# Performance work log

Measured on AMD Instinct MI355X. Metric: run time of the kernel, lower is better.

Reference implementation:

```python
import jax, jax.numpy as jnp
from jax import lax
import numpy as np

D_MODEL = 1024
BATCH = 2
SEQ = 16384
DEPTH = 2

SB_HEADS = 8
SB_HEAD_DIM = 64
SB_BLOCK = 128
SW_Q_HEADS = 8
SW_KV_HEADS = 2
SW_HEAD_DIM = 64
SW_WINDOW = 128
SW_BLOCK = 128
GDN_HEADS = 4
GDN_HEAD_DIM = 128
GDN_CONV = 4
GDN_CHUNK = 64
D_FF = 2816
FFN_CONV = 3
NORM_EPS = 1e-6

SB_WIDTH = SB_HEADS * SB_HEAD_DIM
SW_Q_WIDTH = SW_Q_HEADS * SW_HEAD_DIM
SW_KV_WIDTH = SW_KV_HEADS * SW_HEAD_DIM
GDN_WIDTH = GDN_HEADS * GDN_HEAD_DIM
IN_SPLITS = (SB_WIDTH, SB_WIDTH, SB_WIDTH,
             SW_Q_WIDTH, SW_KV_WIDTH, SW_KV_WIDTH,
             3 * GDN_WIDTH, GDN_WIDTH, GDN_HEADS, GDN_HEADS,
             D_MODEL, D_MODEL, D_MODEL)
IN_COLS = sum(IN_SPLITS)


def rms_norm(t, gain):
    t32 = t.astype(jnp.float32)
    y = t32 * lax.rsqrt(jnp.mean(t32 * t32, axis=-1, keepdims=True) + NORM_EPS)
    return (y * gain.astype(jnp.float32)).astype(t.dtype)


def l2_norm(t):
    return t * lax.rsqrt(jnp.sum(t * t, axis=-1, keepdims=True) + NORM_EPS)


def split_columns(t, sizes):
    out = []
    start = 0
    for s in sizes:
        out.append(t[..., start:start + s])
        start += s
    return out


def causal_dwconv(t, w):
    k_width = w.shape[0]
    seq = t.shape[1]
    tp = jnp.pad(t, ((0, 0), (k_width - 1, 0), (0, 0)))
    y = w[0] * tp[:, 0:seq]
    for k in range(1, k_width):
        y = y + w[k] * tp[:, k:k + seq]
    return y


def stick_breaking_attention(q, k, v):
    b, s, h, d = q.shape
    n = s // SB_BLOCK
    scale = d ** -0.5

    def blocks(t):
        return t.astype(jnp.float32).reshape(b, n, SB_BLOCK, h, d).transpose(1, 0, 3, 2, 4)

    qb, kb, vb = blocks(q), blocks(k), blocks(v)
    local = jnp.arange(SB_BLOCK)

    def query_block(i):
        qi = qb[i]
        q_pos = i * SB_BLOCK + local

        def key_step(m, carry):
            acc, log_rem = carry
            j = i - m
            kj = lax.dynamic_index_in_dim(kb, j, 0, keepdims=False)
            vj = lax.dynamic_index_in_dim(vb, j, 0, keepdims=False)
            z = jnp.einsum('bhqd,bhkd->bhqk', qi, kj) * scale
            valid = (j * SB_BLOCK + local)[None, :] < q_pos[:, None]
            log_stay = jnp.where(valid, jax.nn.log_sigmoid(-z), 0.0)
            later = lax.cumsum(log_stay, axis=3, reverse=True) - log_stay
            w = jnp.where(valid, jnp.exp(jax.nn.log_sigmoid(z) + later + log_rem[..., None]), 0.0)
            acc = acc + jnp.einsum('bhqk,bhkd->bhqd', w, vj)
            log_rem = log_rem + jnp.sum(log_stay, axis=-1)
            return acc, log_rem

        init = (jnp.zeros((b, h, SB_BLOCK, d), jnp.float32), jnp.zeros((b, h, SB_BLOCK), jnp.float32))
        acc, _ = lax.fori_loop(0, i + 1, key_step, init)
        return acc

    out = lax.map(query_block, jnp.arange(n))
    return out.transpose(1, 0, 3, 2, 4).reshape(b, s, h * d)


def sliding_window_attention(q, k, v, sinks):
    b, s, _, d = q.shape
    n = s // SW_BLOCK
    g = SW_Q_HEADS // SW_KV_HEADS
    qb = q.reshape(b, n, SW_BLOCK, SW_KV_HEADS, g, d)

    def band(t):
        tb = t.reshape(b, n, SW_BLOCK, SW_KV_HEADS, d)
        prev = jnp.pad(tb, ((0, 0), (1, 0), (0, 0), (0, 0), (0, 0)))[:, :-1]
        return jnp.concatenate([prev, tb], axis=2)

    kb, vb = band(k), band(v)
    scores = jnp.einsum('bnqhgd,bnshd->bnhgqs', qb, kb,
                        preferred_element_type=jnp.float32) * (d ** -0.5)
    qi = jnp.arange(SW_BLOCK)[:, None] + SW_BLOCK
    si = jnp.arange(2 * SW_BLOCK)[None, :]
    dist = qi - si
    key_pos = jnp.arange(n)[:, None] * SW_BLOCK - SW_BLOCK + si
    valid = ((dist >= 0) & (dist < SW_WINDOW))[None] & (key_pos >= 0)[:, None, :]
    slopes = jnp.exp2(-8.0 * jnp.arange(1, SW_Q_HEADS + 1, dtype=jnp.float32) / SW_Q_HEADS)
    slopes = slopes.reshape(SW_KV_HEADS, g, 1, 1)
    scores = scores - slopes * dist.astype(jnp.float32)
    scores = jnp.where(valid[None, :, None, None], scores, -jnp.inf)
    sink = jnp.broadcast_to(sinks.astype(jnp.float32).reshape(SW_KV_HEADS, g, 1, 1), scores.shape[:-1] + (1,))
    p = jax.nn.softmax(jnp.concatenate([scores, sink], axis=-1), axis=-1)[..., :-1]
    o = jnp.einsum('bnhgqs,bnshd->bnqhgd', p.astype(v.dtype), vb)
    return o.reshape(b, s, SW_Q_HEADS * d)


def gated_delta_rule(q, k, v, g, beta):
    b, s, h, dk = q.shape
    dv = v.shape[-1]
    c = GDN_CHUNK
    n = s // c

    def chunks(t):
        return t.reshape(b, n, c, h, t.shape[-1]).transpose(1, 0, 3, 2, 4)

    q = chunks(q * (dk ** -0.5))
    k = chunks(k)
    v = chunks(v)
    g = g.reshape(b, n, c, h).transpose(1, 0, 3, 2)
    beta = beta.reshape(b, n, c, h).transpose(1, 0, 3, 2)
    gc = jnp.cumsum(g, axis=-1)
    idx = jnp.arange(c)
    causal = idx[:, None] >= idx[None, :]
    strict = idx[:, None] > idx[None, :]
    decay = jnp.exp(jnp.where(causal, gc[..., :, None] - gc[..., None, :], -jnp.inf))
    k_beta = k * beta[..., None]
    lower = jnp.where(strict, jnp.einsum('nbhid,nbhjd->nbhij', k_beta, k) * decay, 0.0)
    eye = jnp.eye(c, dtype=jnp.float32)
    t_inv = lax.linalg.triangular_solve(lower + eye, jnp.broadcast_to(eye, lower.shape),
                                        left_side=True, lower=True, unit_diagonal=True)
    u = t_inv @ (v * beta[..., None])
    w = t_inv @ (k_beta * jnp.exp(gc)[..., None])
    a_intra = jnp.where(causal, jnp.einsum('nbhid,nbhjd->nbhij', q, k) * decay, 0.0)
    q_dec = q * jnp.exp(gc)[..., None]
    k_dec = k * jnp.exp(gc[..., -1:] - gc)[..., None]
    g_last = jnp.exp(gc[..., -1])

    def step(state, xs):
        u_i, w_i, q_i, k_i, a_i, gl = xs
        v_new = u_i - w_i @ state
        o = q_i @ state + a_i @ v_new
        state = state * gl[..., None, None] + jnp.swapaxes(k_i, -1, -2) @ v_new
        return state, o

    state0 = jnp.zeros((b, h, dk, dv), jnp.float32)
    _, o = lax.scan(step, state0, (u, w, q_dec, k_dec, a_intra, g_last))
    return o.transpose(1, 0, 3, 2, 4).reshape(b, s, h, dv)


def setup_inputs(seed: int = 0) -> dict:
    key = jax.random.key(seed)
    ks = jax.random.split(key, 20)
    f32 = jnp.float32

    def gain(k, width):
        return 1.0 + 0.05 * jax.random.normal(k, (DEPTH, width), f32)

    dt = jnp.exp(jax.random.uniform(ks[6], (DEPTH, GDN_HEADS), f32, np.log(1e-3), np.log(1e-1)))
    return {
        'x': jax.random.normal(ks[0], (BATCH, SEQ, D_MODEL), f32),
        'ln_mix_pre': gain(ks[1], D_MODEL),
        'w_in': jax.random.normal(ks[2], (DEPTH, D_MODEL, IN_COLS), f32) * D_MODEL ** -0.5,
        'sw_sinks': 0.5 * jax.random.normal(ks[3], (DEPTH, SW_Q_HEADS), f32),
        'gdn_conv': jax.random.normal(ks[4], (DEPTH, GDN_CONV, 3 * GDN_WIDTH), f32) * GDN_CONV ** -0.5,
        'gdn_a_log': jnp.log(jax.random.uniform(ks[5], (DEPTH, GDN_HEADS), f32, 1.0, 16.0)),
        'gdn_dt_bias': jnp.log(jnp.expm1(dt)),
        'gdn_norm': gain(ks[7], GDN_HEAD_DIM),
        'w_branch_a': jax.random.normal(ks[8], (DEPTH, SB_WIDTH, D_MODEL), f32) * SB_WIDTH ** -0.5,
        'w_branch_b': jax.random.normal(ks[9], (DEPTH, SW_Q_WIDTH, D_MODEL), f32) * SW_Q_WIDTH ** -0.5,
        'w_branch_c': jax.random.normal(ks[10], (DEPTH, GDN_WIDTH, D_MODEL), f32) * GDN_WIDTH ** -0.5,
        'w_out': jax.random.normal(ks[11], (DEPTH, D_MODEL, D_MODEL), f32) * D_MODEL ** -0.5,
        'ln_mix_post': gain(ks[12], D_MODEL),
        'ln_ffn_pre': gain(ks[13], D_MODEL),
        'w_up': jax.random.normal(ks[14], (DEPTH, D_MODEL, 2 * D_FF), f32) * D_MODEL ** -0.5,
        'ffn_conv': jax.random.normal(ks[15], (DEPTH, FFN_CONV, 2 * D_FF), f32) * FFN_CONV ** -0.5,
        'w_down': jax.random.normal(ks[16], (DEPTH, D_FF, D_MODEL), f32) * D_FF ** -0.5,
        'ln_ffn_post': gain(ks[17], D_MODEL),
    }


def reference(x, ln_mix_pre, w_in, sw_sinks, gdn_conv, gdn_a_log, gdn_dt_bias, gdn_norm,
              w_branch_a, w_branch_b, w_branch_c, w_out, ln_mix_post, ln_ffn_pre, w_up,
              ffn_conv, w_down, ln_ffn_post):
    b, s, _ = x.shape
    for layer in range(DEPTH):
        h = rms_norm(x, ln_mix_pre[layer])
        proj = h @ w_in[layer]
        (a_q, a_k, a_v, b_q, b_k, b_v, c_qkv, c_z, c_a, c_b,
         gate_a, gate_b, gate_c) = split_columns(proj, IN_SPLITS)

        y_a = stick_breaking_attention(a_q.reshape(b, s, SB_HEADS, SB_HEAD_DIM),
                                       a_k.reshape(b, s, SB_HEADS, SB_HEAD_DIM),
                                       a_v.reshape(b, s, SB_HEADS, SB_HEAD_DIM)).astype(x.dtype)

        y_b = sliding_window_attention(b_q.reshape(b, s, SW_Q_HEADS, SW_HEAD_DIM),
                                       b_k.reshape(b, s, SW_KV_HEADS, SW_HEAD_DIM),
                                       b_v.reshape(b, s, SW_KV_HEADS, SW_HEAD_DIM),
                                       sw_sinks[layer]).astype(x.dtype)

        qkv = jax.nn.silu(causal_dwconv(c_qkv, gdn_conv[layer]))
        c_q, c_k, c_v = split_columns(qkv.astype(jnp.float32), (GDN_WIDTH, GDN_WIDTH, GDN_WIDTH))
        c_q = l2_norm(c_q.reshape(b, s, GDN_HEADS, GDN_HEAD_DIM))
        c_k = l2_norm(c_k.reshape(b, s, GDN_HEADS, GDN_HEAD_DIM))
        c_v = c_v.reshape(b, s, GDN_HEADS, GDN_HEAD_DIM)
        log_decay = -jnp.exp(gdn_a_log[layer].astype(jnp.float32)) * jax.nn.softplus(
            c_a.astype(jnp.float32) + gdn_dt_bias[layer].astype(jnp.float32))
        beta = jax.nn.sigmoid(c_b.astype(jnp.float32))
        o_c = gated_delta_rule(c_q, c_k, c_v, log_decay, beta)
        y_c = (rms_norm(o_c, gdn_norm[layer]) *
               jax.nn.silu(c_z.astype(jnp.float32).reshape(b, s, GDN_HEADS, GDN_HEAD_DIM)))
        y_c = y_c.reshape(b, s, GDN_WIDTH).astype(x.dtype)

        merged = (jax.nn.sigmoid(gate_a) * (y_a @ w_branch_a[layer])
                  + jax.nn.sigmoid(gate_b) * (y_b @ w_branch_b[layer])
                  + jax.nn.sigmoid(gate_c) * (y_c @ w_branch_c[layer]))
        x = x + rms_norm(merged @ w_out[layer], ln_mix_post[layer])

        h = rms_norm(x, ln_ffn_pre[layer])
        hid = causal_dwconv(h @ w_up[layer], ffn_conv[layer])
        f_gate, f_up = hid[..., :D_FF], hid[..., D_FF:]
        f = (jax.nn.gelu(f_gate, approximate=True) * f_up) @ w_down[layer]
        x = x + rms_norm(f, ln_ffn_post[layer])
    return x
```

## Files before the change

### kernel.hip

```cpp
#include <hip/hip_runtime.h>
#include <hip/hip_bf16.h>
#include <hip/hip_cooperative_groups.h>
#include <cstdio>
namespace cg = cooperative_groups;

#ifndef MULTI_LAUNCH
#define MULTI_LAUNCH 0
#endif

typedef unsigned short u16;
using bf16x8 = __attribute__((ext_vector_type(8))) short;
using f32x16 = __attribute__((ext_vector_type(16))) float;
using v4u = __attribute__((ext_vector_type(4))) unsigned;
using v2u = __attribute__((ext_vector_type(2))) unsigned;

constexpr int SEQ = 16384;
constexpr int NB = 2;
constexpr int TT = NB * SEQ;
constexpr int DM = 1024;
constexpr int INC = 7432;
constexpr int PC = 4352;
constexpr int DFF = 2816;
constexpr int DEPTH = 2;
constexpr int C_AQ = 0, C_AK = 512, C_AV = 1024, C_BQ = 1536, C_BK = 2048, C_BV = 2176, C_CQ = 2304, C_CK = 2816,
              C_CV = 3328, C_CZ = 3840;
constexpr long W_IN = 0;
constexpr long W_GATE = W_IN + 4352L * 1024;
constexpr long W_BR = W_GATE + 3072L * 1024;
constexpr long W_OUT = W_BR + 3L * 1024 * 512;
constexpr long W_UP = W_OUT + 1024L * 1024;
constexpr long W_DOWN = W_UP + 5632L * 1024;
constexpr long W_LAYER = W_DOWN + 1024L * 2816;
constexpr size_t OFF_WT = 0;
constexpr size_t OFF_G = OFF_WT + (size_t)W_LAYER * 2;
constexpr size_t OFF_BETA = OFF_G + (size_t)TT * 4 * 4;
constexpr size_t OFF_CNT = OFF_BETA + (size_t)TT * 4 * 4;
constexpr size_t OFF_GL = OFF_CNT + 4096;
constexpr size_t OFF_H = OFF_GL + 8192;
constexpr size_t OFF_R = OFF_H + (size_t)TT * DM * 2;
constexpr size_t OFF_M = OFF_R + (size_t)TT * PC * 2;
constexpr size_t OFF_SIGC = OFF_M + (size_t)TT * DM * 2;
constexpr size_t WS_NEED = OFF_SIGC + (size_t)TT * DM * 2;
static_assert(WS_NEED <= ((size_t)512 << 20), "workspace budget");
constexpr size_t OFF_ACT = OFF_R;
constexpr size_t OFF_OUTF = OFF_R;
constexpr size_t OFF_OUTF2 = OFF_R + (size_t)TT * DFF * 2;
static_assert(OFF_OUTF2 + (size_t)TT * DM * 4 <= WS_NEED, "ws layout");

constexpr int SMEM_BYTES = 73728;
constexpr int LDT = 72;
constexpr int LDC = 132;

struct Params {
  const float* x; const float* ln_mix_pre; const float* w_in; const float* sw_sinks; const float* gdn_conv;
  const float* gdn_a_log; const float* gdn_dt_bias; const float* gdn_norm; const float* w_br[3]; const float* w_out;
  const float* ln_mix_post; const float* ln_ffn_pre; const float* w_up; const float* ffn_conv; const float* w_down;
  const float* ln_ffn_post; float* out; unsigned char* ws;
};

__shared__ __attribute__((aligned(16))) unsigned char smem_raw[SMEM_BYTES];

__device__ __forceinline__ int tid_op() { int t = threadIdx.x; asm volatile("" : "+v"(t)); return t; }
__device__ __forceinline__ int bid_op() { int b = blockIdx.x; asm volatile("" : "+s"(b)); return b; }
__device__ __forceinline__ float bf2f(u16 h) { return __uint_as_float(((unsigned)h) << 16); }
__device__ __forceinline__ u16 f2bf(float f) { return __builtin_bit_cast(u16, (__bf16)f); }
typedef __bf16 bf16v2 __attribute__((ext_vector_type(2)));
__device__ __forceinline__ unsigned pack2(float a, float b) {
  const bf16v2 v = {(__bf16)a, (__bf16)b};
  return __builtin_bit_cast(unsigned, v);
}
__device__ __forceinline__ float lo16(unsigned w) { return __uint_as_float(w << 16); }
__device__ __forceinline__ float hi16(unsigned w) { return __uint_as_float(w & 0xffff0000u); }
__device__ __forceinline__ float wave_sum(float v) {
#pragma unroll
  for (int m = 32; m >= 1; m >>= 1) v += __shfl_xor(v, m);
  return v;
}
__device__ __forceinline__ void lds_barrier() { asm volatile("s_waitcnt lgkmcnt(0)\n\ts_barrier" ::: "memory"); }
__device__ __forceinline__ float sigmoidf_(float x) { return 1.f / (1.f + __expf(-x)); }
__device__ __forceinline__ float softplusf_(float x) { return fmaxf(x, 0.f) + __logf(1.f + __expf(-fabsf(x))); }

__device__ __forceinline__ void transpose_job(const Params& p, int job) {
  const int layer = job / 4608;
  int r = job % 4608;
  const float* src; long ld; int K; long dsto; int col0; int nt, kt;
  u16* wt = (u16*)(p.ws + OFF_WT);
  if (r < 1088) { K = 1024; nt = r / 16; kt = r % 16; src = p.w_in + (long)layer * DM * INC; ld = INC; col0 = nt * 64; dsto = W_IN; }
  else if (r < 1856) { r -= 1088; K = 1024; nt = r / 16; kt = r % 16; src = p.w_in + (long)layer * DM * INC; ld = INC; col0 = 4360 + nt * 64; dsto = W_GATE; }
  else if (r < 2240) { r -= 1856; const int br = r / 128; r %= 128; K = 512; nt = r / 8; kt = r % 8; src = (br == 0 ? p.w_br[0] : (br == 1 ? p.w_br[1] : p.w_br[2])) + (long)layer * 512 * 1024; ld = 1024; col0 = nt * 64; dsto = W_BR + (long)br * 1024 * 512; }
  else if (r < 2496) { r -= 2240; K = 1024; nt = r / 16; kt = r % 16; src = p.w_out + (long)layer * 1024 * 1024; ld = 1024; col0 = nt * 64; dsto = W_OUT; }
  else if (r < 3904) { r -= 2496; K = 1024; nt = r / 16; kt = r % 16; src = p.w_up + (long)layer * 1024 * 5632; ld = 5632; col0 = (nt & 1) * DFF + (nt >> 1) * 64; dsto = W_UP; }
  else { r -= 3904; K = 2816; nt = r / 44; kt = r % 44; src = p.w_down + (long)layer * 2816 * 1024; ld = 1024; col0 = nt * 64; dsto = W_DOWN; }
  float* tile = (float*)smem_raw;
  const int tid = tid_op();
  __syncthreads();
  {
    const int tx = tid & 63, ty = tid >> 6;
    const float* s = src + (long)(kt * 64) * ld + col0 + tx;
#pragma unroll 4
    for (int kk = ty; kk < 64; kk += 4) tile[kk * 65 + tx] = s[(long)kk * ld];
  }
  __syncthreads();
  {
    const int c2 = tid & 31, r0 = tid >> 5;
    unsigned* d = (unsigned*)(wt + dsto + (long)(nt * 64) * K + kt * 64);
#pragma unroll
    for (int i = 0; i < 8; ++i) {
      const int rr = r0 + 8 * i;
      d[((long)rr * K) / 2 + c2] = pack2(tile[(2 * c2) * 65 + rr], tile[(2 * c2 + 1) * 65 + rr]);
    }
  }
}

__device__ __forceinline__ void rownorm_phase(const Params& p, int mode, const u16* upd, const float* gpost, const float* gpre, int abl) {
  const int tid = tid_op(), lane = tid & 63, wid = tid >> 6;
  float* sW = (float*)smem_raw;
  __syncthreads();
  if (abl >= 0) {
    const float* w = p.w_in + (long)abl * DM * INC + 4352;
    for (int k = tid; k < 1024; k += 256) {
      const float4 a = *(const float4*)(w + (long)k * INC);
      const float4 b = *(const float4*)(w + (long)k * INC + 4);
      sW[0 * 1024 + k] = a.x; sW[1 * 1024 + k] = a.y; sW[2 * 1024 + k] = a.z; sW[3 * 1024 + k] = a.w;
      sW[4 * 1024 + k] = b.x; sW[5 * 1024 + k] = b.y; sW[6 * 1024 + k] = b.z; sW[7 * 1024 + k] = b.w;
    }
  }
  __syncthreads();
  u16* H = (u16*)(p.ws + OFF_H);
  float* G = (float*)(p.ws + OFF_G);
  float* BT = (float*)(p.ws + OFF_BETA);
  for (int row = bid_op() * 4 + wid; row < TT; row += gridDim.x * 4) {
    float4 xv[4];
    if (mode == 0) {
#pragma unroll
      for (int i = 0; i < 4; ++i) xv[i] = *(const float4*)(p.x + (long)row * DM + lane * 4 + 256 * i);
    } else {
      float4 u[4];
      float ss = 0.f;
#pragma unroll
      for (int i = 0; i < 4; ++i) {
        const uint2 ub_ = *(const uint2*)(upd + (long)row * DM + lane * 4 + 256 * i);
        u[i] = make_float4(lo16(ub_.x), hi16(ub_.x), lo16(ub_.y), hi16(ub_.y));
        ss += u[i].x * u[i].x + u[i].y * u[i].y + u[i].z * u[i].z + u[i].w * u[i].w;
      }
      ss = wave_sum(ss);
      const float rs = rsqrtf(ss * (1.f / 1024.f) + 1e-6f);
#pragma unroll
      for (int i = 0; i < 4; ++i) {
        const float4 o = *(const float4*)(p.out + (long)row * DM + lane * 4 + 256 * i);
        const float4 g = *(const float4*)(gpost + lane * 4 + 256 * i);
        xv[i].x = o.x + u[i].x * rs * g.x; xv[i].y = o.y + u[i].y * rs * g.y;
        xv[i].z = o.z + u[i].z * rs * g.z; xv[i].w = o.w + u[i].w * rs * g.w;
      }
    }
#pragma unroll
    for (int i = 0; i < 4; ++i) *(float4*)(p.out + (long)row * DM + lane * 4 + 256 * i) = xv[i];
    if (gpre) {
      float ss = 0.f;
#pragma unroll
      for (int i = 0; i < 4; ++i) ss += xv[i].x * xv[i].x + xv[i].y * xv[i].y + xv[i].z * xv[i].z + xv[i].w * xv[i].w;
      ss = wave_sum(ss);
      const float rs = rsqrtf(ss * (1.f / 1024.f) + 1e-6f);
      float4 hv[4];
#pragma unroll
      for (int i = 0; i < 4; ++i) {
        const float4 g = *(const float4*)(gpre + lane * 4 + 256 * i);
        hv[i].x = xv[i].x * rs * g.x; hv[i].y = xv[i].y * rs * g.y; hv[i].z = xv[i].z * rs * g.z; hv[i].w = xv[i].w * rs * g.w;
        uint2 pk; pk.x = pack2(hv[i].x, hv[i].y); pk.y = pack2(hv[i].z, hv[i].w);
        *(uint2*)(H + (long)row * DM + lane * 4 + 256 * i) = pk;
      }
      if (abl >= 0) {
        float pj[8];
#pragma unroll
        for (int j = 0; j < 8; ++j) {
          float a = 0.f;
#pragma unroll
          for (int i = 0; i < 4; ++i) {
            const float4 w = *(const float4*)(sW + j * 1024 + lane * 4 + 256 * i);
            a += hv[i].x * w.x + hv[i].y * w.y + hv[i].z * w.z + hv[i].w * w.w;
          }
          pj[j] = wave_sum(a);
        }
        if (lane == 0) {
#pragma unroll
          for (int j = 0; j < 4; ++j) {
            const float A = __expf(p.gdn_a_log[abl * 4 + j]);
            G[(long)row * 4 + j] = -A * softplusf_(pj[j] + p.gdn_dt_bias[abl * 4 + j]);
            BT[(long)row * 4 + j] = sigmoidf_(pj[4 + j]);
          }
        }
      }
    }
  }
}

template <int NJ, bool MASK = false>
__device__ __forceinline__ void gemm_core(const u16* __restrict__ A, long lda, int grow0, int row_lo, int row_hi,
                                          const u16* __restrict__ Bt, long ldb, int K, f32x16 (&acc)[2][NJ]) {
  const int tid = tid_op(), lane = tid & 63, wid = tid >> 6, wm = wid >> 1, wn = wid & 1;
  u16* sA = (u16*)smem_raw;
  u16* sB = sA + 2 * 128 * LDT;
  const int srow = tid >> 3, sc = (tid & 7) * 8;
  v4u ra0[4], rb0[2 * NJ], ra1[4], rb1[2 * NJ], ra2[4], rb2[2 * NJ], ra3[4], rb3[2 * NJ];
  const u16* bp = Bt + (long)srow * ldb + sc;
  const u16* apr[4];
  bool av[4];
#pragma unroll
  for (int i = 0; i < 4; ++i) {
    const int gr = grow0 + srow + 32 * i;
    av[i] = (gr >= row_lo) && (gr < row_hi);
    apr[i] = A + (long)min(max(gr, row_lo), row_hi - 1) * lda + sc;
  }
  const int nk = K / 64;
  const v4u zero4 = {0u, 0u, 0u, 0u};
#define G_LOAD(RA, RB, KT)                                                                              \
  {                                                                                                     \
    const int k0_ = (KT) * 64;                                                                          \
    _Pragma("unroll") for (int i = 0; i < 4; ++i) RA[i] = *(const v4u*)(apr[i] + k0_);                   \
    _Pragma("unroll") for (int i = 0; i < 2 * NJ; ++i) RB[i] = *(const v4u*)(bp + (long)(32 * i) * ldb + k0_);           \
  }
#define G_STORE(RA, RB, BUF)                                                                            \
  {                                                                                                     \
    u16* dA_ = sA + (BUF) * 128 * LDT;                                                                  \
    u16* dB_ = sB + (BUF) * 128 * LDT;                                                                  \
    _Pragma("unroll") for (int i = 0; i < 4; ++i) *(v4u*)(dA_ + (srow + 32 * i) * LDT + sc) = av[i] ? RA[i] : zero4; \
    _Pragma("unroll") for (int i = 0; i < 2 * NJ; ++i) *(v4u*)(dB_ + (srow + 32 * i) * LDT + sc) = RB[i]; \
  }
#define G_FRAGS(ST, KS)                                                                                 \
  {                                                                                                     \
    _Pragma("unroll") for (int i = 0; i < 2; ++i) af[ST][i] = *(const bf16x8*)(cA + i * 32 * LDT + (KS) * 16); \
    _Pragma("unroll") for (int j = 0; j < NJ; ++j) bfr[ST][j] = *(const bf16x8*)(cB + j * 32 * LDT + (KS) * 16); \
  }
#define G_COMPUTE(BUF, RA, RB, DOST, LA, LB, LKT, NEXT)                                                 \
  {                                                                                                     \
    const u16* cA = sA + (BUF) * 128 * LDT + (wm * 64 + fr) * LDT + fh;                                 \
    const u16* cB = sB + (BUF) * 128 * LDT + (wn * 32 * NJ + fr) * LDT + fh;                            \
    const u16* nA = sA + ((BUF) ^ 1) * 128 * LDT + (wm * 64 + fr) * LDT + fh;                           \
    const u16* nB = sB + ((BUF) ^ 1) * 128 * LDT + (wn * 32 * NJ + fr) * LDT + fh;                      \
    u16* dA_ = sA + ((BUF) ^ 1) * 128 * LDT + srow * LDT + sc;                                          \
    u16* dB_ = sB + ((BUF) ^ 1) * 128 * LDT + srow * LDT + sc;                                          \
    const bool dost_ = (DOST);                                                                          \
    const bool next_ = (NEXT);                                                                          \
    const int lk0_ = (LKT) * 64;                                                                        \
    constexpr int NMF = 2 * NJ, NFR = 2 + NJ, NE = 4 + 2 * NJ;                                          \
    _Pragma("unroll") for (int ks = 0; ks < 4; ++ks) {                                                  \
                  \
      if (ks == 3) lds_barrier();                                                                       \
      _Pragma("unroll") for (int m = 0; m < NMF; ++m) {                                                 \
        const int t_ = ks * NMF + m;                                                                    \
        if (ks < 3) {                                                                                   \
          _Pragma("unroll") for (int f = 0; f < NFR; ++f)                                               \
            if ((f * NMF) / NFR == m) {                                                                 \
              if (f < 2) af[(ks + 1) & 1][f] = *(const bf16x8*)(cA + f * 32 * LDT + (ks + 1) * 16);     \
              else bfr[(ks + 1) & 1][f - 2] = *(const bf16x8*)(cB + (f - 2) * 32 * LDT + (ks + 1) * 16); \
            }                                                                                           \
        } else if (next_) {                                                                             \
          _Pragma("unroll") for (int f = 0; f < NFR; ++f)                                               \
            if ((f * NMF) / NFR == m) {                                                                 \
              if (f < 2) af[0][f] = *(const bf16x8*)(nA + f * 32 * LDT);                                \
              else bfr[0][f - 2] = *(const bf16x8*)(nB + (f - 2) * 32 * LDT);                           \
            }                                                                                           \
        }                                                                                               \
        _Pragma("unroll") for (int e = 0; e < NE; ++e) {                                                \
          if ((e * 4 * NMF) / NE == t_) {                                                               \
            if (e < 4) LA[e] = *(const v4u*)(apr[e] + lk0_);                                            \
            else LB[e - 4] = *(const v4u*)(bp + (long)(32 * (e - 4)) * ldb + lk0_);                     \
          }                                                                                             \
          if (dost_ && (e * 3 * NMF) / NE == t_) {                                                      \
            if (e < 4) *(v4u*)(dA_ + 32 * e * LDT) = (!MASK || av[e]) ? RA[e] : zero4;                  \
            else *(v4u*)(dB_ + 32 * (e - 4) * LDT) = RB[e - 4];                                         \
          }                                                                                             \
        }                                                                                               \
        __builtin_amdgcn_sched_barrier(0);                                                              \
        acc[m / NJ][m % NJ] = __builtin_amdgcn_mfma_f32_32x32x16_bf16(af[ks & 1][m / NJ], bfr[ks & 1][m % NJ], \
                                                                       acc[m / NJ][m % NJ], 0, 0, 0);   \
        __builtin_amdgcn_sched_barrier(0);                                                              \
      }                                                                                                 \
    }                                                                                                   \
  }
  __syncthreads();
  G_LOAD(ra0, rb0, 0);
  G_LOAD(ra1, rb1, 1);
  G_LOAD(ra2, rb2, 2);
  G_STORE(ra0, rb0, 0);
  __syncthreads();
  const int fr = lane & 31, fh = (lane >> 5) * 8;
  bf16x8 af[2][2], bfr[2][NJ];
#pragma unroll
  for (int i = 0; i < 2; ++i) af[0][i] = *(const bf16x8*)(sA + (wm * 64 + fr + i * 32) * LDT + fh);
#pragma unroll
  for (int j = 0; j < NJ; ++j) bfr[0][j] = *(const bf16x8*)(sB + (wn * 32 * NJ + fr + j * 32) * LDT + fh);
  for (int kt = 0; kt < nk; kt += 4) {
    G_COMPUTE(0, ra1, rb1, true, ra3, rb3, min(kt + 3, nk - 1), true);
    G_COMPUTE(1, ra2, rb2, true, ra0, rb0, min(kt + 4, nk - 1), true);
    G_COMPUTE(0, ra3, rb3, true, ra1, rb1, min(kt + 5, nk - 1), true);
    G_COMPUTE(1, ra0, rb0, kt + 4 < nk, ra2, rb2, min(kt + 6, nk - 1), kt + 4 < nk);
  }
#undef G_LOAD
#undef G_STORE
#undef G_COMPUTE
#undef G_FRAGS
}


template <int NJ>
__device__ __forceinline__ void gemm_glds(const u16* __restrict__ A, long lda, int grow0, const u16* __restrict__ Bt,
                                          long ldb, int K, f32x16 (&acc)[2][NJ]) {
  const int tid = tid_op(), lane = tid & 63, wid = tid >> 6, wm = wid >> 1, wn = wid & 1;
  const int fr = lane & 31, h = lane >> 5;
  unsigned char* sm = smem_raw;
  constexpr int STG = 32768, BOFF = 16384;
  const int lrow = tid >> 3, lcp = tid & 7, lsw = (lrow >> 1) & 7;
  const u16* ag = A + (long)(grow0 + lrow) * lda + ((lcp ^ lsw) * 8);
  const u16* bg = Bt + (long)lrow * ldb + ((lcp ^ lsw) * 8);
  const int nk = K / 64;
  const int fsw = (fr >> 1) & 7;
  int foff[4];
#pragma unroll
  for (int ks = 0; ks < 4; ++ks) foff[ks] = ((2 * ks + h) ^ fsw) * 16;
  const unsigned char* fA = sm + (wm * 64 + fr) * 128;
  const unsigned char* fB = sm + BOFF + (wn * 32 * NJ + fr) * 128;
#define L_ISSUE_A(STAGE, KT, I) \
  __builtin_amdgcn_global_load_lds((const unsigned*)(ag + (long)(32 * (I)) * lda + (KT) * 64), \
                                   (__attribute__((address_space(3))) unsigned*)(sm + (STAGE) * STG + (I) * 4096 + tid * 16), 16, 0, 0)
#define L_ISSUE_B(STAGE, KT, I) \
  __builtin_amdgcn_global_load_lds((const unsigned*)(bg + (long)(32 * (I)) * ldb + (KT) * 64), \
                                   (__attribute__((address_space(3))) unsigned*)(sm + (STAGE) * STG + BOFF + (I) * 4096 + tid * 16), 16, 0, 0)
#define L_FRAGS(ST, STAGE, KS)                                                                          \
  {                                                                                                     \
    _Pragma("unroll") for (int i = 0; i < 2; ++i)                                                       \
      af[ST][i] = *(const bf16x8*)(fA + (STAGE) * STG + i * 32 * 128 + foff[KS]);                       \
    _Pragma("unroll") for (int j = 0; j < NJ; ++j)                                                      \
      bfr[ST][j] = *(const bf16x8*)(fB + (STAGE) * STG + j * 32 * 128 + foff[KS]);                      \
  }
  lds_barrier();
#pragma unroll
  for (int i = 0; i < 4; ++i) L_ISSUE_A(0, 0, i);
#pragma unroll
  for (int i = 0; i < 2 * NJ; ++i) L_ISSUE_B(0, 0, i);
#pragma unroll
  for (int i = 0; i < 4; ++i) L_ISSUE_A(1, 1, i);
#pragma unroll
  for (int i = 0; i < 2 * NJ; ++i) L_ISSUE_B(1, 1, i);
  if (NJ == 2) asm volatile("s_waitcnt vmcnt(8)" ::: "memory");
  else asm volatile("s_waitcnt vmcnt(6)" ::: "memory");
  lds_barrier();
  bf16x8 af[2][2], bfr[2][NJ];
  L_FRAGS(0, 0, 0);
  constexpr int NMF = 2 * NJ, NFR = 2 + NJ, NE = 4 + 2 * NJ;
#define L_TILE(STAGE, KT)                                                                               \
  {                                                                                                     \
    const bool next_ = (KT) + 1 < nk;                                                                   \
    const bool load2_ = (KT) + 2 < nk;                                                                  \
    _Pragma("unroll") for (int ks = 0; ks < 4; ++ks) {                                                  \
      if (ks == 3) {                                                                                    \
        asm volatile("s_waitcnt vmcnt(0)" ::: "memory");     \
        lds_barrier();                                                                                  \
      }                                                                                                 \
      _Pragma("unroll") for (int m = 0; m < NMF; ++m) {                                                 \
        if (ks < 3) {                                                                                   \
          _Pragma("unroll") for (int f = 0; f < NFR; ++f)                                               \
            if ((f * NMF) / NFR == m) {                                                                 \
              if (f < 2) af[(ks + 1) & 1][f] = *(const bf16x8*)(fA + (STAGE) * STG + f * 32 * 128 + foff[(ks + 1) & 3]); \
              else bfr[(ks + 1) & 1][f - 2] = *(const bf16x8*)(fB + (STAGE) * STG + (f - 2) * 32 * 128 + foff[(ks + 1) & 3]); \
            }                                                                                           \
        } else {                                                                                        \
          if (next_) {                                                                                  \
            _Pragma("unroll") for (int f = 0; f < NFR; ++f)                                             \
              if ((f * NMF) / NFR == m) {                                                               \
                if (f < 2) af[0][f] = *(const bf16x8*)(fA + ((STAGE) ^ 1) * STG + f * 32 * 128 + foff[0]); \
                else bfr[0][f - 2] = *(const bf16x8*)(fB + ((STAGE) ^ 1) * STG + (f - 2) * 32 * 128 + foff[0]); \
              }                                                                                         \
          }                                                                                             \
          if (load2_) {                                                                                 \
            _Pragma("unroll") for (int e = 0; e < NE; ++e)                                              \
              if ((e * NMF) / NE == m) {                                                                \
                if (e < 4) L_ISSUE_A(STAGE, (KT) + 2, e);                                               \
                else L_ISSUE_B(STAGE, (KT) + 2, e - 4);                                                 \
              }                                                                                         \
          }                                                                                             \
        }                                                                                               \
        __builtin_amdgcn_sched_barrier(0);                                                              \
        acc[m / NJ][m % NJ] = __builtin_amdgcn_mfma_f32_32x32x16_bf16(af[ks & 1][m / NJ], bfr[ks & 1][m % NJ], \
                                                                       acc[m / NJ][m % NJ], 0, 0, 0);   \
        __builtin_amdgcn_sched_barrier(0);                                                              \
      }                                                                                                 \
    }                                                                                                   \
  }
  for (int kt = 0; kt < nk; kt += 2) {
    L_TILE(0, kt);
    L_TILE(1, kt + 1);
  }
#undef L_ISSUE_A
#undef L_ISSUE_B
#undef L_FRAGS
#undef L_TILE
}


template <int OFF>
__device__ __forceinline__ bf16x8 lds_rd128(unsigned addr) {
  bf16x8 r;
  asm volatile("ds_read_b128 %0, %1 offset:%2" : "=v"(r) : "v"(addr), "n"(OFF));
  return r;
}
template <int N>
__device__ __forceinline__ void lgk_wait() { asm volatile("s_waitcnt lgkmcnt(%0)" ::"n"(N)); }

__device__ __forceinline__ void gemm_glds2(const u16* __restrict__ A, long lda, int grow0, const u16* __restrict__ Bt,
                                           long ldb, int K, f32x16 (&acc)[2][2]) {
  const int tid = tid_op(), lane = tid & 63, wid = tid >> 6, wm = wid >> 1, wn = wid & 1;
  const int fr = lane & 31, h = lane >> 5;
  unsigned char* sm = smem_raw;
  constexpr int STG = 32768, BOFF = 16384;
  const int lrow = tid >> 3, lcp = tid & 7, lsw = (lrow >> 1) & 7;
  const u16* ag = A + (long)(grow0 + lrow) * lda + ((lcp ^ lsw) * 8);
  const u16* bg = Bt + (long)lrow * ldb + ((lcp ^ lsw) * 8);
  const int nk = K / 64;
  const int fsw = (fr >> 1) & 7;
  const unsigned lbase = (unsigned)(unsigned long long)(__attribute__((address_space(3))) unsigned char*)smem_raw;
  unsigned aA[4], aB[4];
#pragma unroll
  for (int ks = 0; ks < 4; ++ks) {
    const unsigned fo = ((2 * ks + h) ^ fsw) * 16;
    aA[ks] = lbase + (wm * 64 + fr) * 128 + fo;
    aB[ks] = lbase + BOFF + (wn * 64 + fr) * 128 + fo;
  }
#define L_ISSUE_A(STAGE, KT, I) \
  __builtin_amdgcn_global_load_lds((const unsigned*)(ag + (long)(32 * (I)) * lda + (KT) * 64), \
                                   (__attribute__((address_space(3))) unsigned*)(sm + (STAGE) * STG + (I) * 4096 + tid * 16), 16, 0, 0)
#define L_ISSUE_B(STAGE, KT, I) \
  __builtin_amdgcn_global_load_lds((const unsigned*)(bg + (long)(32 * (I)) * ldb + (KT) * 64), \
                                   (__attribute__((address_space(3))) unsigned*)(sm + (STAGE) * STG + BOFF + (I) * 4096 + tid * 16), 16, 0, 0)
#define MF(I, J, AF, BF) acc[I][J] = __builtin_amdgcn_mfma_f32_32x32x16_bf16(AF, BF, acc[I][J], 0, 0, 0)
#define SB0 __builtin_amdgcn_sched_barrier(0)
  lds_barrier();
#pragma unroll
  for (int i = 0; i < 4; ++i) L_ISSUE_A(0, 0, i);
#pragma unroll
  for (int i = 0; i < 4; ++i) L_ISSUE_B(0, 0, i);
#pragma unroll
  for (int i = 0; i < 4; ++i) L_ISSUE_A(1, 1, i);
#pragma unroll
  for (int i = 0; i < 4; ++i) L_ISSUE_B(1, 1, i);
  asm volatile("s_waitcnt vmcnt(8)" ::: "memory");
  lds_barrier();
  bf16x8 a0[2], b0[2], a1[2], b1[2];
  a0[0] = lds_rd128<0>(aA[0]); a0[1] = lds_rd128<4096>(aA[0]);
  b0[0] = lds_rd128<0>(aB[0]); b0[1] = lds_rd128<4096>(aB[0]);
#define KSTEP(SOFF, KSN, CA, CB, NA, NB)                                      \
  SB0; NA[0] = lds_rd128<SOFF>(aA[KSN]);          lgk_wait<1>(); SB0; MF(0, 0, CA[0], CB[0]); \
  SB0; NA[1] = lds_rd128<SOFF + 4096>(aA[KSN]);   lgk_wait<2>(); SB0; MF(0, 1, CA[0], CB[1]); \
  SB0; NB[0] = lds_rd128<SOFF>(aB[KSN]);          lgk_wait<3>(); SB0; MF(1, 0, CA[1], CB[0]); \
  SB0; NB[1] = lds_rd128<SOFF + 4096>(aB[KSN]);   lgk_wait<4>(); SB0; MF(1, 1, CA[1], CB[1]); SB0;
#define KLAST(STAGE, NOFF, KT)                                                                          \
  asm volatile("s_waitcnt vmcnt(0)" ::: "memory");                                                      \
  lds_barrier();                                                                                        \
  SB0; if (next_) a0[0] = lds_rd128<NOFF>(aA[0]);                                                       \
  if (load2_) { L_ISSUE_A(STAGE, (KT) + 2, 0); L_ISSUE_A(STAGE, (KT) + 2, 1); }                         \
  SB0; MF(0, 0, a1[0], b1[0]);                                                                          \
  SB0; if (next_) a0[1] = lds_rd128<NOFF + 4096>(aA[0]);                                                \
  if (load2_) { L_ISSUE_A(STAGE, (KT) + 2, 2); L_ISSUE_A(STAGE, (KT) + 2, 3); }                         \
  SB0; MF(0, 1, a1[0], b1[1]);                                                                          \
  SB0; if (next_) b0[0] = lds_rd128<NOFF>(aB[0]);                                                       \
  if (load2_) { L_ISSUE_B(STAGE, (KT) + 2, 0); L_ISSUE_B(STAGE, (KT) + 2, 1); }                         \
  SB0; MF(1, 0, a1[1], b1[0]);                                                                          \
  SB0; if (next_) b0[1] = lds_rd128<NOFF + 4096>(aB[0]);                                                \
  if (load2_) { L_ISSUE_B(STAGE, (KT) + 2, 2); L_ISSUE_B(STAGE, (KT) + 2, 3); }                         \
  SB0; MF(1, 1, a1[1], b1[1]); SB0;
  for (int kt = 0; kt < nk; kt += 2) {
    {
      const bool next_ = true, load2_ = kt + 2 < nk;
      KSTEP(0, 1, a0, b0, a1, b1)
      KSTEP(0, 2, a1, b1, a0, b0)
      KSTEP(0, 3, a0, b0, a1, b1)
      KLAST(0, 32768, kt)
    }
    {
      const bool next_ = kt + 2 < nk, load2_ = kt + 3 < nk;
      KSTEP(32768, 1, a0, b0, a1, b1)
      KSTEP(32768, 2, a1, b1, a0, b0)
      KSTEP(32768, 3, a0, b0, a1, b1)
      KLAST(1, 0, kt + 1)
    }
  }
  lgk_wait<0>();
#undef L_ISSUE_A
#undef L_ISSUE_B
#undef MF
#undef SB0
#undef KSTEP
#undef KLAST
}

template <int NJ>
__device__ __forceinline__ void acc_zero(f32x16 (&acc)[2][NJ]) {
#pragma unroll
  for (int i = 0; i < 2; ++i)
#pragma unroll
    for (int j = 0; j < NJ; ++j)
#pragma unroll
      for (int r = 0; r < 16; ++r) acc[i][j][r] = 0.f;
}

template <int NJ>
__device__ __forceinline__ void acc_to_lds(const f32x16 (&acc)[2][NJ]) {
  const int tid = tid_op(), lane = tid & 63, wid = tid >> 6, wm = wid >> 1, wn = wid & 1;
  float* sC = (float*)smem_raw;
#pragma unroll
  for (int i = 0; i < 2; ++i)
#pragma unroll
    for (int j = 0; j < NJ; ++j)
#pragma unroll
      for (int r = 0; r < 16; ++r) {
        const int row = wm * 64 + i * 32 + (r & 3) + 8 * (r >> 2) + 4 * (lane >> 5);
        const int col = wn * 32 * NJ + j * 32 + (lane & 31);
        sC[row * LDC + col] = acc[i][j][r];
      }
  __syncthreads();
}

template <int NCOL>
__device__ __forceinline__ void store_bf16_tile(u16* C, long ldc) {
  const float* sC = (const float*)smem_raw;
  const int tid = tid_op();
  constexpr int TPR = NCOL / 8;
  constexpr int RPI = 256 / TPR;
  const int r0 = tid / TPR, c = (tid % TPR) * 8;
#pragma unroll
  for (int i = 0; i < 128 / RPI; ++i) {
    const int r = r0 + RPI * i;
    const float4 a = *(const float4*)(sC + r * LDC + c);
    const float4 b = *(const float4*)(sC + r * LDC + c + 4);
    uint4 o; o.x = pack2(a.x, a.y); o.y = pack2(a.z, a.w); o.z = pack2(b.x, b.y); o.w = pack2(b.z, b.w);
    *(uint4*)(C + (long)r * ldc + c) = o;
  }
}
__device__ __forceinline__ void store_f32_tile(float* C, long ldc) {
  const float* sC = (const float*)smem_raw;
  const int tid = tid_op();
  const int r0 = tid >> 5, c = (tid & 31) * 4;
#pragma unroll 4
  for (int i = 0; i < 16; ++i) {
    const int r = r0 + 8 * i;
    *(float4*)(C + (long)r * ldc + c) = *(const float4*)(sC + r * LDC + c);
  }
}

__device__ __forceinline__ int xcd_linear(int k) {
  const int G = gridDim.x, bid = bid_op();
  return k * G + (bid & 7) * (G >> 3) + (bid >> 3);
}
__device__ __forceinline__ void tile_mn(int L, int Mt, int Nt, int& m, int& n) {
  const int band = L / (8 * Nt), rem = L - band * 8 * Nt;
  const int R = min(8, Mt - 8 * band);
  n = rem / R;
  m = 8 * band + (rem - n * R);
}

__device__ __forceinline__ void phase_inproj(const Params& p, int layer) {
  const u16* H = (const u16*)(p.ws + OFF_H);
  const u16* W = (const u16*)(p.ws + OFF_WT) + W_IN;
  u16* P = (u16*)(p.ws + OFF_R);
  const int tid = tid_op(), lane = tid & 63, wid = tid >> 6;
  constexpr int N_PLAIN = 256 * 22, N_CONV = 264 * 12;
  for (int kk = 0;; ++kk) {
    const int id = xcd_linear(kk);
    if (kk * (int)gridDim.x >= N_PLAIN + N_CONV) break;
    if (id >= N_PLAIN + N_CONV) continue;
    f32x16 acc[2][2];
    acc_zero<2>(acc);
    if (id < N_PLAIN) {
      int m, nn;
      tile_mn(id, 256, 22, m, nn);
      const int ncol = nn < 18 ? nn * 128 : 3840 + (nn - 18) * 128;
      gemm_glds2(H, DM, m * 128, W + (long)ncol * DM, DM, DM, acc);
      acc_to_lds<2>(acc);
      store_bf16_tile<128>(P + (long)(m * 128) * PC + ncol, PC);
    } else {
      int mt, nt;
      tile_mn(id - N_PLAIN, 264, 12, mt, nt);
      const int b = mt / 132, tt = mt % 132;
      const int grow0 = b * SEQ + 125 * tt - 3;
      const int row_lo = b * SEQ, row_hi = (b + 1) * SEQ;
      const int ncol = C_CQ + nt * 128;
      if (grow0 >= row_lo && grow0 + 128 <= row_hi) gemm_glds2(H, DM, grow0, W + (long)ncol * DM, DM, DM, acc);
      else gemm_core<2, true>(H, DM, grow0, row_lo, row_hi, W + (long)ncol * DM, DM, DM, acc);
      acc_to_lds<2>(acc);
      const float* sC = (const float*)smem_raw;
      const float* cw = p.gdn_conv + (long)layer * 4 * 1536 + nt * 128 + 2 * lane;
      const float2 w0 = *(const float2*)(cw), w1 = *(const float2*)(cw + 1536), w2 = *(const float2*)(cw + 2 * 1536),
                   w3 = *(const float2*)(cw + 3 * 1536);
      const int rs = 3 + 32 * wid, re = min(rs + 32, 128);
      float2 x0 = *(const float2*)(sC + (rs - 3) * LDC + 2 * lane);
      float2 x1 = *(const float2*)(sC + (rs - 2) * LDC + 2 * lane);
      float2 x2 = *(const float2*)(sC + (rs - 1) * LDC + 2 * lane);
      for (int r = rs; r < re; ++r) {
        const float2 x3 = *(const float2*)(sC + r * LDC + 2 * lane);
        float ya = w0.x * x0.x + w1.x * x1.x + w2.x * x2.x + w3.x * x3.x;
        float yb = w0.y * x0.y + w1.y * x1.y + w2.y * x2.y + w3.y * x3.y;
        ya = ya * sigmoidf_(ya);
        yb = yb * sigmoidf_(yb);
        if (nt < 8) {
          const float ss = wave_sum(ya * ya + yb * yb);
          const float sc = rsqrtf(ss + 1e-6f);
          ya *= sc; yb *= sc;
        }
        const int gr = grow0 + r;
        if (gr < row_hi) *(unsigned*)(P + (long)gr * PC + ncol + 2 * lane) = pack2(ya, yb);
        x0 = x1; x1 = x2; x2 = x3;
      }
    }
  }
}

__device__ __forceinline__ void merge_tile(const Params& p, int m, int nq, int mode) {
  const u16* H = (const u16*)(p.ws + OFF_H);
  const u16* WL = (const u16*)(p.ws + OFF_WT);
  u16* P = (u16*)(p.ws + OFF_R);
  u16* SIGC = (u16*)(p.ws + OFF_SIGC);
  const int n0 = nq * 64;
  const int tid = tid_op();
  const int r0 = tid >> 3, c = (tid & 7) * 8;
  u16* part = P + (long)(m * 128) * PC + C_AK + n0;
  u16* sigp = SIGC + (long)(m * 128) * DM + n0;
  if (mode == 1) {
    f32x16 mg[2][1];
    acc_zero<1>(mg);
#pragma unroll 1
    for (int br = 0; br < 2; ++br) {
      f32x16 ga[2][1];
      acc_zero<1>(ga);
      gemm_core<1>(H, DM, m * 128, 0, TT, WL + W_GATE + (long)(br * 1024 + n0) * DM, DM, DM, ga);
#pragma unroll
      for (int i = 0; i < 2; ++i)
#pragma unroll
        for (int r = 0; r < 16; ++r) ga[i][0][r] = sigmoidf_(ga[i][0][r]);
      f32x16 ba[2][1];
      acc_zero<1>(ba);
      const int ycol = br == 0 ? C_AQ : C_BQ;
      gemm_core<1>(P + ycol, PC, m * 128, 0, TT, WL + W_BR + (long)br * 1024 * 512 + (long)n0 * 512, 512, 512, ba);
#pragma unroll
      for (int i = 0; i < 2; ++i)
#pragma unroll
        for (int r = 0; r < 16; ++r) mg[i][0][r] += ga[i][0][r] * ba[i][0][r];
    }
    acc_to_lds<1>(mg);
    store_bf16_tile<64>(part, PC);
    f32x16 gc[2][1];
    acc_zero<1>(gc);
    gemm_core<1>(H, DM, m * 128, 0, TT, WL + W_GATE + (long)(2 * 1024 + n0) * DM, DM, DM, gc);
#pragma unroll
    for (int i = 0; i < 2; ++i)
#pragma unroll
      for (int r = 0; r < 16; ++r) gc[i][0][r] = sigmoidf_(gc[i][0][r]);
    acc_to_lds<1>(gc);
    store_bf16_tile<64>(sigp, DM);
  } else {
    f32x16 ba[2][1];
    acc_zero<1>(ba);
    gemm_core<1>(P + C_CZ, PC, m * 128, 0, TT, WL + W_BR + 2L * 1024 * 512 + (long)n0 * 512, 512, 512, ba);
    acc_to_lds<1>(ba);
    const float* sC = (const float*)smem_raw;
    u16* outp = (u16*)(p.ws + OFF_M) + (long)(m * 128) * DM + n0;
#pragma unroll
    for (int i = 0; i < 4; ++i) {
      const int r = r0 + 32 * i;
      float4 x = *(const float4*)(sC + r * LDC + c);
      float4 y = *(const float4*)(sC + r * LDC + c + 4);
      const uint4 v = *(const uint4*)(part + (long)r * PC + c);
      const uint4 g = *(const uint4*)(sigp + (long)r * DM + c);
      x.x = lo16(v.x) + lo16(g.x) * x.x; x.y = hi16(v.x) + hi16(g.x) * x.y;
      x.z = lo16(v.y) + lo16(g.y) * x.z; x.w = hi16(v.y) + hi16(g.y) * x.w;
      y.x = lo16(v.z) + lo16(g.z) * y.x; y.y = hi16(v.z) + hi16(g.z) * y.y;
      y.z = lo16(v.w) + lo16(g.w) * y.z; y.w = hi16(v.w) + hi16(g.w) * y.w;
      uint4 o; o.x = pack2(x.x, x.y); o.y = pack2(x.z, x.w); o.z = pack2(y.x, y.y); o.w = pack2(y.z, y.w);
      *(uint4*)(outp + (long)r * DM + c) = o;
    }
  }
}

__device__ __forceinline__ void phase_merge(const Params& p, int layer) {
  (void)layer;
  for (int kk = 0;; ++kk) {
    const int id = xcd_linear(kk);
    if (kk * (int)gridDim.x >= 256 * 16) break;
    if (id >= 256 * 16) continue;
    int m, nq;
    tile_mn(id, 256, 16, m, nq);
    merge_tile(p, m, nq, 2);
  }
}

__device__ __forceinline__ void phase_gemm_f32(const u16* A, long lda, const u16* Wt, int K, u16* C) {
  for (int kk = 0;; ++kk) {
    const int id = xcd_linear(kk);
    if (kk * (int)gridDim.x >= 256 * 8) break;
    if (id >= 256 * 8) continue;
    int m, nq;
    tile_mn(id, 256, 8, m, nq);
    const int n0 = nq * 128;
    f32x16 acc[2][2];
    acc_zero<2>(acc);
    gemm_glds2(A, lda, m * 128, Wt + (long)n0 * K, K, K, acc);
    acc_to_lds<2>(acc);
    store_bf16_tile<128>(C + (long)(m * 128) * DM + n0, DM);
  }
}

__device__ __forceinline__ void phase_up(const Params& p, int layer) {
  const u16* H = (const u16*)(p.ws + OFF_H);
  const u16* W = (const u16*)(p.ws + OFF_WT) + W_UP;
  u16* ACT = (u16*)(p.ws + OFF_ACT);
  const int tid = tid_op();
  for (int kk = 0;; ++kk) {
    const int id = xcd_linear(kk);
    if (kk * (int)gridDim.x >= 262 * 44) break;
    if (id >= 262 * 44) continue;
    int mt, nb;
    tile_mn(id, 262, 44, mt, nb);
    const int b = mt / 131, tt = mt % 131;
    const int grow0 = b * SEQ + 126 * tt - 2;
    const int row_lo = b * SEQ, row_hi = (b + 1) * SEQ;
    f32x16 acc[2][2];
    acc_zero<2>(acc);
    if (grow0 >= row_lo && grow0 + 128 <= row_hi) gemm_glds2(H, DM, grow0, W + (long)(nb * 128) * DM, DM, DM, acc);
    else gemm_core<2, true>(H, DM, grow0, row_lo, row_hi, W + (long)(nb * 128) * DM, DM, DM, acc);
    acc_to_lds<2>(acc);
    const float* sC = (const float*)smem_raw;
    const int c = tid & 63, rg = tid >> 6;
    const float* fc = p.ffn_conv + (long)layer * 3 * 5632 + nb * 64 + c;
    const float g0 = fc[0], g1 = fc[5632], g2 = fc[2 * 5632];
    const float u0 = fc[DFF], u1 = fc[5632 + DFF], u2 = fc[2 * 5632 + DFF];
    const int rs = 2 + 32 * rg, re = min(rs + 32, 128);
    float ga = sC[(rs - 2) * LDC + c], gb = sC[(rs - 1) * LDC + c];
    float ua = sC[(rs - 2) * LDC + 64 + c], ub = sC[(rs - 1) * LDC + 64 + c];
    for (int r = rs; r < re; ++r) {
      const float gc = sC[r * LDC + c], uc = sC[r * LDC + 64 + c];
      const float fg = g0 * ga + g1 * gb + g2 * gc;
      const float fu = u0 * ua + u1 * ub + u2 * uc;
      const float t = 0.7978845608028654f * (fg + 0.044715f * fg * fg * fg);
      const float ge = fg / (1.f + __expf(-2.f * t));
      const int gr = grow0 + r;
      if (gr < row_hi) ACT[(long)gr * DFF + nb * 64 + c] = f2bf(ge * fu);
      ga = gb; gb = gc; ua = ub; ub = uc;
    }
  }
}

__device__ __forceinline__ bf16x8 pack8(const f32x16& v, int s) {
  typedef unsigned u32x4_ __attribute__((ext_vector_type(4)));
  u32x4_ r;
#pragma unroll
  for (int j = 0; j < 4; ++j) r[j] = pack2(v[8 * s + 2 * j], v[8 * s + 2 * j + 1]);
  return __builtin_bit_cast(bf16x8, r);
}
constexpr int ATT_LK = 72, ATT_LV = 136;
#define ATT_LOAD(KT, COLK, COLV)                                                            \
  {                                                                                         \
    const u16* kp_ = P + (rb + (long)(KT) * 128 + key_l) * PC + 32 * dq;                    \
    _Pragma("unroll") for (int i = 0; i < 4; ++i) {                                         \
      pk[i] = *(const v4u*)(kp_ + (COLK) + 8 * i);                                          \
      pv[i] = *(const v4u*)(kp_ + (COLV) + 8 * i);                                          \
    }                                                                                       \
  }
#define ATT_STORE()                                                                         \
  {                                                                                         \
    _Pragma("unroll") for (int i = 0; i < 4; ++i) *(v4u*)(sK + key_l * ATT_LK + 32 * dq + 8 * i) = pk[i]; \
    const int kpos_ = (key_l & ~12) | (((key_l >> 2) & 1) << 3) | (((key_l >> 3) & 1) << 2); \
    _Pragma("unroll") for (int i = 0; i < 4; ++i) {                                         \
      _Pragma("unroll") for (int e = 0; e < 4; ++e) {                                       \
        const unsigned w_ = pv[i][e];                                                       \
        sVT[(32 * dq + 8 * i + 2 * e) * ATT_LV + kpos_] = (u16)(w_ & 0xffffu);              \
        sVT[(32 * dq + 8 * i + 2 * e + 1) * ATT_LV + kpos_] = (u16)(w_ >> 16);              \
      }                                                                                     \
    }                                                                                       \
  }

__device__ __forceinline__ void sb_item(u16* P, int b, int hh, int qb) {
  const int tid = tid_op(), lane = tid & 63, wid = tid >> 6, fr = lane & 31, h5 = lane >> 5;
  u16* sK = (u16*)smem_raw;
  u16* sVT = sK + 128 * ATT_LK;
  const long rb = (long)b * SEQ;
  const int tq = qb * 128 + 32 * wid + fr;
  const float THR2 = -150.1f;
  bf16x8 qf[4];
  {
    const u16* qp = P + (rb + tq) * PC + C_AQ + hh * 64 + 8 * h5;
#pragma unroll
    for (int ks = 0; ks < 4; ++ks) qf[ks] = *(const bf16x8*)(qp + 16 * ks);
  }
  f32x16 oacc[2];
#pragma unroll
  for (int dt = 0; dt < 2; ++dt)
#pragma unroll
    for (int r = 0; r < 16; ++r) oacc[dt][r] = 0.f;
  float lrem = 0.f;
  const float qs = 0.125f * 1.4426950408889634f;
  const int key_l = tid & 127, dq = tid >> 7;
  v4u pk[4], pv[4];
  ATT_LOAD(qb, C_AK + hh * 64, C_AV + hh * 64);
  for (int kt = qb; kt >= 0; --kt) {
    __syncthreads();
    ATT_STORE();
    if (kt > 0) ATT_LOAD(kt - 1, C_AK + hh * 64, C_AV + hh * 64);
    __syncthreads();
    const bool diag = (kt == qb);
    if (__any(lrem > THR2)) {
#pragma unroll 1
      for (int st = diag ? wid : 3; st >= 0; --st) {
        f32x16 s;
#pragma unroll
        for (int r = 0; r < 16; ++r) s[r] = 0.f;
#pragma unroll
        for (int ks = 0; ks < 4; ++ks) {
          const bf16x8 a = *(const bf16x8*)(sK + (32 * st + fr) * ATT_LK + 16 * ks + 8 * h5);
          s = __builtin_amdgcn_mfma_f32_32x32x16_bf16(a, qf[ks], s, 0, 0, 0);
        }
        const bool mask_tile = diag && (st == wid);
        const int kbase = kt * 128 + 32 * st + 4 * h5;
        float ls[16];
#pragma unroll
        for (int r = 0; r < 16; ++r) {
          const float z = s[r] * qs;
          const float e = __builtin_amdgcn_exp2f(-fabsf(z));
          const float sp = fmaxf(z, 0.f) + __builtin_amdgcn_logf(1.f + e);
          const bool valid = !mask_tile || (kbase + 8 * (r >> 2) + (r & 3) < tq);
          ls[r] = valid ? -sp : 0.f;
          s[r] = valid ? z - sp : -INFINITY;
        }
        float G[4], Pg[4];
#pragma unroll
        for (int g = 0; g < 4; ++g) {
          G[g] = (ls[4 * g] + ls[4 * g + 1]) + (ls[4 * g + 2] + ls[4 * g + 3]);
          Pg[g] = __shfl_xor(G[g], 32);
        }
        const float T3 = G[3] + Pg[3], T2 = G[2] + Pg[2], T1 = G[1] + Pg[1], T0 = G[0] + Pg[0];
        float ab[4];
        ab[3] = lrem;
        ab[2] = lrem + T3;
        ab[1] = ab[2] + T2;
        ab[0] = ab[1] + T1;
        const float lnew = ab[0] + T0;
#pragma unroll
        for (int g = 0; g < 4; ++g) {
          float run = ab[g] + (h5 == 0 ? Pg[g] : 0.f);
#pragma unroll
          for (int e = 3; e >= 0; --e) {
            const float la = s[4 * g + e];
            s[4 * g + e] = __builtin_amdgcn_exp2f(la + run);
            run += ls[4 * g + e];
          }
        }
        lrem = lnew;
        const bf16x8 vb0 = pack8(s, 0), vb1 = pack8(s, 1);
#pragma unroll
        for (int dt = 0; dt < 2; ++dt) {
          const bf16x8 a0 = *(const bf16x8*)(sVT + (32 * dt + fr) * ATT_LV + 32 * st + 8 * h5);
          const bf16x8 a1 = *(const bf16x8*)(sVT + (32 * dt + fr) * ATT_LV + 32 * st + 16 + 8 * h5);
          oacc[dt] = __builtin_amdgcn_mfma_f32_32x32x16_bf16(a0, vb0, oacc[dt], 0, 0, 0);
          oacc[dt] = __builtin_amdgcn_mfma_f32_32x32x16_bf16(a1, vb1, oacc[dt], 0, 0, 0);
        }
      }
    }
    if (!__syncthreads_or(lrem > THR2)) break;
  }
  {
    u16* op = P + (rb + tq) * PC + C_AQ + hh * 64 + 4 * h5;
#pragma unroll
    for (int dt = 0; dt < 2; ++dt)
#pragma unroll
      for (int g = 0; g < 4; ++g) {
        uint2 o; o.x = pack2(oacc[dt][4 * g], oacc[dt][4 * g + 1]); o.y = pack2(oacc[dt][4 * g + 2], oacc[dt][4 * g + 3]);
        *(uint2*)(op + 32 * dt + 8 * g) = o;
      }
  }
}

__device__ __forceinline__ void swa_item(const Params& p, int layer, u16* P, int b, int qb, int hq) {
  const int tid = tid_op(), lane = tid & 63, wid = tid >> 6, fr = lane & 31, h5 = lane >> 5;
  u16* sK = (u16*)smem_raw;
  u16* sVT = sK + 128 * ATT_LK;
  const long rb = (long)b * SEQ;
  const int tq = qb * 128 + 32 * wid + fr;
  const int kvh = hq >> 2;
  const float L2E = 1.4426950408889634f;
  const float qs = 0.125f * L2E;
  const float slope2 = exp2f(-(float)(hq + 1)) * L2E;
  bf16x8 qf[4];
  u16* qp = P + (rb + tq) * PC + C_BQ + hq * 64;
#pragma unroll
  for (int ks = 0; ks < 4; ++ks) qf[ks] = *(const bf16x8*)(qp + 8 * h5 + 16 * ks);
  f32x16 oacc[2];
#pragma unroll
  for (int dt = 0; dt < 2; ++dt)
#pragma unroll
    for (int r = 0; r < 16; ++r) oacc[dt][r] = 0.f;
  float m = p.sw_sinks[layer * 8 + hq] * L2E;
  float l = (h5 == 0) ? 1.f : 0.f;
  const int key_l = tid & 127, dq = tid >> 7;
  v4u pk[4], pv[4];
  ATT_LOAD(qb, C_BK + kvh * 64, C_BV + kvh * 64);
  for (int kt = qb; kt >= 0 && kt >= qb - 1; --kt) {
    __syncthreads();
    ATT_STORE();
    if (kt == qb && kt > 0) ATT_LOAD(kt - 1, C_BK + kvh * 64, C_BV + kvh * 64);
    __syncthreads();
    const bool diag = (kt == qb);
    const int st_hi = diag ? wid : 3, st_lo = diag ? 0 : wid;
#pragma unroll 1
    for (int st = st_hi; st >= st_lo; --st) {
      f32x16 s;
#pragma unroll
      for (int r = 0; r < 16; ++r) s[r] = 0.f;
#pragma unroll
      for (int ks = 0; ks < 4; ++ks) {
        const bf16x8 a = *(const bf16x8*)(sK + (32 * st + fr) * ATT_LK + 16 * ks + 8 * h5);
        s = __builtin_amdgcn_mfma_f32_32x32x16_bf16(a, qf[ks], s, 0, 0, 0);
      }
      const int kbase = kt * 128 + 32 * st + 4 * h5;
      float mx = m;
#pragma unroll
      for (int r = 0; r < 16; ++r) {
        const int dist = tq - (kbase + 8 * (r >> 2) + (r & 3));
        const bool valid = (dist >= 0) && (dist < 128);
        s[r] = valid ? s[r] * qs - slope2 * (float)dist : -INFINITY;
        mx = fmaxf(mx, s[r]);
      }
      mx = fmaxf(mx, __shfl_xor(mx, 32));
      const float corr = __builtin_amdgcn_exp2f(m - mx);
      m = mx;
      float ps = 0.f;
#pragma unroll
      for (int r = 0; r < 16; ++r) {
        s[r] = __builtin_amdgcn_exp2f(s[r] - mx);
        ps += s[r];
      }
      l = l * corr + ps;
#pragma unroll
      for (int dt = 0; dt < 2; ++dt)
#pragma unroll
        for (int r = 0; r < 16; ++r) oacc[dt][r] *= corr;
      const bf16x8 vb0 = pack8(s, 0), vb1 = pack8(s, 1);
#pragma unroll
      for (int dt = 0; dt < 2; ++dt) {
        const bf16x8 a0 = *(const bf16x8*)(sVT + (32 * dt + fr) * ATT_LV + 32 * st + 8 * h5);
        const bf16x8 a1 = *(const bf16x8*)(sVT + (32 * dt + fr) * ATT_LV + 32 * st + 16 + 8 * h5);
        oacc[dt] = __builtin_amdgcn_mfma_f32_32x32x16_bf16(a0, vb0, oacc[dt], 0, 0, 0);
        oacc[dt] = __builtin_amdgcn_mfma_f32_32x32x16_bf16(a1, vb1, oacc[dt], 0, 0, 0);
      }
    }
  }
  l += __shfl_xor(l, 32);
  const float inv = 1.f / l;
#pragma unroll
  for (int dt = 0; dt < 2; ++dt)
#pragma unroll
    for (int g = 0; g < 4; ++g) {
      uint2 o;
      o.x = pack2(oacc[dt][4 * g] * inv, oacc[dt][4 * g + 1] * inv);
      o.y = pack2(oacc[dt][4 * g + 2] * inv, oacc[dt][4 * g + 3] * inv);
      *(uint2*)(qp + 4 * h5 + 32 * dt + 8 * g) = o;
    }
}

__device__ __forceinline__ int permg(int g) { return (g & ~3) | ((g & 1) << 1) | ((g >> 1) & 1); }

__device__ __forceinline__ void gdn_prep_item(const Params& p, u16* P, int b, int h, int n) {
  const int tid = tid_op(), lane = tid & 63, wid = tid >> 6, fr = lane & 31, h5 = lane >> 5, fh = h5 * 8;
  u16* sK = (u16*)smem_raw;
  u16* sQ = sK + 64 * 136;
  u16* sVT = sQ + 64 * 136;
  u16* sKT = sVT + 128 * 72;
  float* sGc = (float*)(sKT + 128 * 72);
  float* sEg = sGc + 64;
  float* sEgl = sGc + 128;
  float* sBe = sGc + 192;
  const long row0 = (long)b * SEQ + n * 64;
  const int ci = (b * 4 + h) * 256 + n;
  u16* kdT = (u16*)(p.ws + OFF_M) + (long)ci * 12288;
  u16* aout = kdT + 8192;
  const float* G = (const float*)(p.ws + OFF_G);
  const float* BT = (const float*)(p.ws + OFF_BETA);
  const float scale = 0.08838834764831845f;
  __syncthreads();
  if (wid == 0) {
    float g = G[(row0 + lane) * 4 + h];
#pragma unroll
    for (int o = 1; o < 64; o <<= 1) { const float t = __shfl_up(g, o); if (lane >= o) g += t; }
    const float glast = __shfl(g, 63);
    sGc[lane] = g; sEg[lane] = __expf(g); sEgl[lane] = __expf(glast - g); sBe[lane] = BT[(row0 + lane) * 4 + h];
    if (lane == 63) ((float*)(p.ws + OFF_GL))[ci] = __expf(g);
  }
#pragma unroll
  for (int i = 0; i < 4; ++i) {
    const int ch = tid + 256 * i, r = ch >> 4, c = (ch & 15) * 8;
    const u16* src = P + (row0 + r) * PC + h * 128 + c;
    *(uint4*)(sQ + r * 136 + c) = *(const uint4*)(src + C_CQ);
    *(uint4*)(sK + r * 136 + c) = *(const uint4*)(src + C_CK);
  }
  __syncthreads();
  const int bi = wid >> 1, bj = wid & 1;
  f32x16 kk, qk;
#pragma unroll
  for (int r = 0; r < 16; ++r) { kk[r] = 0.f; qk[r] = 0.f; }
  if (!(bi == 0 && bj == 1)) {
#pragma unroll
    for (int ks = 0; ks < 8; ++ks) {
      const bf16x8 ak = *(const bf16x8*)(sK + (32 * bi + fr) * 136 + ks * 16 + fh);
      const bf16x8 aq = *(const bf16x8*)(sQ + (32 * bi + fr) * 136 + ks * 16 + fh);
      const bf16x8 bk = *(const bf16x8*)(sK + (32 * bj + fr) * 136 + ks * 16 + fh);
      kk = __builtin_amdgcn_mfma_f32_32x32x16_bf16(ak, bk, kk, 0, 0, 0);
      qk = __builtin_amdgcn_mfma_f32_32x32x16_bf16(aq, bk, qk, 0, 0, 0);
    }
  }
#pragma unroll
  for (int i = 0; i < 8; ++i) {
    const int gi = tid + 256 * i, r = gi >> 5, g = gi & 31;
    const uint2 v = *(const uint2*)(sQ + r * 136 + 4 * g);
    const float f = scale * sEg[r];
    uint2 o; o.x = pack2(lo16(v.x) * f, hi16(v.x) * f); o.y = pack2(lo16(v.y) * f, hi16(v.y) * f);
    *(uint2*)(P + (row0 + r) * PC + C_CQ + h * 128 + 4 * permg(g)) = o;
  }
#pragma unroll
  for (int i = 0; i < 8; ++i) {
    const int gi = tid + 256 * i, dk = gi & 127, tg = gi >> 7;
    float kd[4], kb[4];
#pragma unroll
    for (int e = 0; e < 4; ++e) {
      const float kv = bf2f(sK[(4 * tg + e) * 136 + dk]);
      kd[e] = kv * sEgl[4 * tg + e];
      kb[e] = kv * sBe[4 * tg + e] * sEg[4 * tg + e];
    }
    uint2 o; o.x = pack2(kd[0], kd[1]); o.y = pack2(kd[2], kd[3]);
    *(uint2*)(kdT + dk * 64 + 4 * permg(tg)) = o;
    uint2 o2; o2.x = pack2(kb[0], kb[1]); o2.y = pack2(kb[2], kb[3]);
    *(uint2*)(sKT + dk * 72 + 4 * tg) = o2;
  }
#pragma unroll
  for (int i = 0; i < 4; ++i) {
    const int ch = tid + 256 * i, r = ch >> 4, c = (ch & 15) * 8;
    const uint4 v = *(const uint4*)(P + (row0 + r) * PC + C_CV + h * 128 + c);
    const float be = sBe[r];
    sVT[(c + 0) * 72 + r] = f2bf(lo16(v.x) * be); sVT[(c + 1) * 72 + r] = f2bf(hi16(v.x) * be);
    sVT[(c + 2) * 72 + r] = f2bf(lo16(v.y) * be); sVT[(c + 3) * 72 + r] = f2bf(hi16(v.y) * be);
    sVT[(c + 4) * 72 + r] = f2bf(lo16(v.z) * be); sVT[(c + 5) * 72 + r] = f2bf(hi16(v.z) * be);
    sVT[(c + 6) * 72 + r] = f2bf(lo16(v.w) * be); sVT[(c + 7) * 72 + r] = f2bf(hi16(v.w) * be);
  }
  __syncthreads();
  float* sL = (float*)sQ;
  u16* sA = sK;
  u16* sT = sK + 64 * 64;
#pragma unroll
  for (int r = 0; r < 16; ++r) {
    const int i = 32 * bi + (r & 3) + 8 * (r >> 2) + 4 * h5, j = 32 * bj + fr;
    const float dec = (i >= j) ? __expf(sGc[i] - sGc[j]) : 0.f;
    sL[i * 68 + j] = (i > j) ? sBe[i] * kk[r] * dec : 0.f;
    sA[i * 64 + j] = f2bf((i >= j) ? scale * qk[r] * dec : 0.f);
  }
  __syncthreads();
  if (wid == 0) {
    float t[64];
#pragma unroll
    for (int i = 0; i < 64; ++i) {
      float s = (i == lane) ? 1.f : 0.f;
#pragma unroll
      for (int j = 0; j < i; ++j) s -= sL[i * 68 + j] * t[j];
      t[i] = s;
      sT[i * 72 + lane] = f2bf(s);
    }
  } else {
    for (int g = tid - 64; g < 1024; g += 192) {
      const int r = g >> 4, gg = g & 15;
      *(uint2*)(aout + r * 64 + 4 * permg(gg)) = *(const uint2*)(sA + r * 64 + 4 * gg);
    }
  }
  __syncthreads();
  f32x16 ua[2], wa[2];
#pragma unroll
  for (int mi = 0; mi < 2; ++mi)
#pragma unroll
    for (int r = 0; r < 16; ++r) { ua[mi][r] = 0.f; wa[mi][r] = 0.f; }
#pragma unroll
  for (int ks = 0; ks < 4; ++ks) {
    const bf16x8 bu = *(const bf16x8*)(sVT + (32 * wid + fr) * 72 + ks * 16 + fh);
    const bf16x8 bw = *(const bf16x8*)(sKT + (32 * wid + fr) * 72 + ks * 16 + fh);
#pragma unroll
    for (int mi = 0; mi < 2; ++mi) {
      const bf16x8 at = *(const bf16x8*)(sT + (32 * mi + fr) * 72 + ks * 16 + fh);
      ua[mi] = __builtin_amdgcn_mfma_f32_32x32x16_bf16(at, bu, ua[mi], 0, 0, 0);
      wa[mi] = __builtin_amdgcn_mfma_f32_32x32x16_bf16(at, bw, wa[mi], 0, 0, 0);
    }
  }
  u16* sWs = sQ;
  {
    const int dv = 32 * wid + fr;
    u16* ub = P + (row0 + (dv >> 1)) * PC + C_CV + h * 128 + (dv & 1) * 64;
#pragma unroll
    for (int mi = 0; mi < 2; ++mi) {
#pragma unroll
      for (int q = 0; q < 4; ++q) {
        uint2 o; o.x = pack2(ua[mi][4 * q], ua[mi][4 * q + 1]); o.y = pack2(ua[mi][4 * q + 2], ua[mi][4 * q + 3]);
        *(uint2*)(ub + 32 * mi + 8 * q + 4 * h5) = o;
      }
#pragma unroll
      for (int r = 0; r < 16; ++r) {
        const int i = 32 * mi + (r & 3) + 8 * (r >> 2) + 4 * h5;
        sWs[i * 136 + dv] = f2bf(wa[mi][r]);
      }
    }
  }
  __syncthreads();
#pragma unroll
  for (int i = 0; i < 8; ++i) {
    const int gi = tid + 256 * i, r = gi >> 5, g = gi & 31;
    *(uint2*)(P + (row0 + r) * PC + C_CK + h * 128 + 4 * permg(g)) = *(const uint2*)(sWs + r * 136 + 4 * g);
  }
}

__device__ __forceinline__ void gdn_scan_item(const Params& p, u16* P, int b, int h) {
  const int tid0 = tid_op();
  u16* sW = (u16*)smem_raw;
  u16* sQd = sW + 64 * 136;
  u16* sKd = sQd + 64 * 136;
  u16* sAa = sKd + 128 * 72;
  const u16* MB = (const u16*)(p.ws + OFF_M) + (long)((b * 4 + h) * 256) * 12288;
  const float* GL = (const float*)(p.ws + OFF_GL) + (b * 4 + h) * 256;
  f32x16 S[4];
#pragma unroll
  for (int kt = 0; kt < 4; ++kt)
#pragma unroll
    for (int r = 0; r < 16; ++r) S[kt][r] = 0.f;
  v4u rw[4], rq[4], rk[4], ra[2];
  v2u ru[8];
  float gl_next;
#define GDN_ISSUE_A(NN)                                                                               \
  {                                                                                                   \
    const long row0_ = (long)b * SEQ + (NN) * 64;                                                     \
    _Pragma("unroll") for (int i = 0; i < 4; ++i) {                                                   \
      const int ch = tid + 256 * i, r = ch >> 4, c = (ch & 15) * 8;                                   \
      const u16* src = P + (row0_ + r) * PC + h * 128 + c;                                            \
      rw[i] = *(const v4u*)(src + C_CK);                                                              \
      rq[i] = *(const v4u*)(src + C_CQ);                                                              \
    }                                                                                                 \
  }
#define GDN_ISSUE_B(NN)                                                                               \
  {                                                                                                   \
    const u16* mb = MB + (long)(NN) * 12288;                                                          \
    _Pragma("unroll") for (int i = 0; i < 4; ++i) rk[i] = *(const v4u*)(mb + (tid + 256 * i) * 8);    \
    _Pragma("unroll") for (int i = 0; i < 2; ++i) ra[i] = *(const v4u*)(mb + 8192 + (tid + 256 * i) * 8); \
  }
#define GDN_ISSUE_U(NN)                                                                               \
  {                                                                                                   \
    const u16* ub = P + ((long)b * SEQ + (NN) * 64 + (dv >> 1)) * PC + C_CV + h * 128 + (dv & 1) * 64 + 4 * h5; \
    _Pragma("unroll") for (int i = 0; i < 8; ++i) ru[i] = *(const v2u*)(ub + 8 * i);                  \
  }
  {
    const int tid = tid0, lane = tid & 63, wid = tid >> 6, fr = lane & 31, h5 = lane >> 5, dv = 32 * wid + fr;
    GDN_ISSUE_A(0);
    GDN_ISSUE_B(0);
    GDN_ISSUE_U(0);
    gl_next = GL[0];
  }
  for (int n = 0; n < 256; ++n) {
    const long row0 = (long)b * SEQ + n * 64;
    const int nn = (n + 1 < 256) ? n + 1 : 255;
    int tl_ = tid0;
    asm volatile("" : "+v"(tl_));
    const int tid = tl_, lane = tid & 63, wid = tid >> 6, fr = lane & 31, h5 = lane >> 5, fh = h5 * 8, dv = 32 * wid + fr;
    lds_barrier();
#pragma unroll
    for (int i = 0; i < 4; ++i) {
      const int ch = tid + 256 * i, r = ch >> 4, c = (ch & 15) * 8;
      *(v4u*)(sW + r * 136 + c) = rw[i];
      *(v4u*)(sQd + r * 136 + c) = rq[i];
      const int r2 = ch >> 3, c2 = (ch & 7) * 8;
      *(v4u*)(sKd + r2 * 72 + c2) = rk[i];
    }
#pragma unroll
    for (int i = 0; i < 2; ++i) {
      const int ch = tid + 256 * i, r2 = ch >> 3, c2 = (ch & 7) * 8;
      *(v4u*)(sAa + r2 * 72 + c2) = ra[i];
    }
    const float gl = gl_next;
    gl_next = GL[nn];
    lds_barrier();
    f32x16 vn[2];
#pragma unroll
    for (int mi = 0; mi < 2; ++mi)
#pragma unroll
      for (int r = 0; r < 16; ++r) vn[mi][r] = 0.f;
    {
      bf16x8 fa[2][2];
#pragma unroll
      for (int mi = 0; mi < 2; ++mi) fa[0][mi] = *(const bf16x8*)(sW + (32 * mi + fr) * 136 + fh);
      const long rown_ = (long)b * SEQ + nn * 64;
      const u16* mbn_ = MB + (long)nn * 12288;
#pragma unroll
      for (int it = 0; it < 8; ++it) {
        if (it + 1 < 8) {
#pragma unroll
          for (int mi = 0; mi < 2; ++mi) fa[(it + 1) & 1][mi] = *(const bf16x8*)(sW + (32 * mi + fr) * 136 + 16 * (it + 1) + fh);
        }
        if (it < 4) {
          const int ch = tid + 256 * it, r = ch >> 4, c = (ch & 15) * 8;
          const u16* src = P + (rown_ + r) * PC + h * 128 + c;
          rw[it] = *(const v4u*)(src + C_CK);
          rq[it] = *(const v4u*)(src + C_CQ);
        } else {
          rk[it - 4] = *(const v4u*)(mbn_ + (tid + 256 * (it - 4)) * 8);
          if (it < 6) ra[it - 4] = *(const v4u*)(mbn_ + 8192 + (tid + 256 * (it - 4)) * 8);
        }
        __builtin_amdgcn_sched_barrier(0);
        const bf16x8 sb = pack8(S[it >> 1], it & 1);
#pragma unroll
        for (int mi = 0; mi < 2; ++mi) vn[mi] = __builtin_amdgcn_mfma_f32_32x32x16_bf16(fa[it & 1][mi], sb, vn[mi], 0, 0, 0);
        __builtin_amdgcn_sched_barrier(0);
      }
    }
#pragma unroll
    for (int mi = 0; mi < 2; ++mi)
#pragma unroll
      for (int q = 0; q < 4; ++q) {
        const v2u u2 = ru[mi * 4 + q];
        vn[mi][4 * q + 0] = lo16(u2.x) - vn[mi][4 * q + 0];
        vn[mi][4 * q + 1] = hi16(u2.x) - vn[mi][4 * q + 1];
        vn[mi][4 * q + 2] = lo16(u2.y) - vn[mi][4 * q + 2];
        vn[mi][4 * q + 3] = hi16(u2.y) - vn[mi][4 * q + 3];
      }
    bf16x8 vb[2][2];
#pragma unroll
    for (int mi = 0; mi < 2; ++mi)
#pragma unroll
      for (int s = 0; s < 2; ++s) vb[mi][s] = pack8(vn[mi], s);
    __builtin_amdgcn_sched_barrier(0);
    {
      f32x16 oo[2];
#pragma unroll
      for (int mi = 0; mi < 2; ++mi)
#pragma unroll
        for (int r = 0; r < 16; ++r) oo[mi][r] = 0.f;
      bf16x8 fa[2][2];
#pragma unroll
      for (int mi = 0; mi < 2; ++mi) fa[0][mi] = *(const bf16x8*)(sQd + (32 * mi + fr) * 136 + fh);
#pragma unroll
      for (int it = 0; it < 12; ++it) {
        if (it + 1 < 8) {
#pragma unroll
          for (int mi = 0; mi < 2; ++mi) fa[(it + 1) & 1][mi] = *(const bf16x8*)(sQd + (32 * mi + fr) * 136 + 16 * (it + 1) + fh);
        } else if (it + 1 < 12) {
          const int j = it + 1 - 8;
#pragma unroll
          for (int s = 0; s < 2; ++s) fa[(it + 1) & 1][s] = *(const bf16x8*)(sAa + (32 * (j >> 1) + fr) * 72 + 32 * (j & 1) + 16 * s + fh);
        }
        __builtin_amdgcn_sched_barrier(0);
        if (it < 8) {
          const bf16x8 sb = pack8(S[it >> 1], it & 1);
#pragma unroll
          for (int mi = 0; mi < 2; ++mi) oo[mi] = __builtin_amdgcn_mfma_f32_32x32x16_bf16(fa[it & 1][mi], sb, oo[mi], 0, 0, 0);
        } else {
          const int j = it - 8;
#pragma unroll
          for (int s = 0; s < 2; ++s) oo[j >> 1] = __builtin_amdgcn_mfma_f32_32x32x16_bf16(fa[it & 1][s], vb[j & 1][s], oo[j >> 1], 0, 0, 0);
        }
        __builtin_amdgcn_sched_barrier(0);
      }
      u16* ob = P + (row0 + (dv >> 1)) * PC + C_CV + h * 128 + (dv & 1) * 64 + 4 * h5;
#pragma unroll
      for (int mi = 0; mi < 2; ++mi)
#pragma unroll
        for (int q = 0; q < 4; ++q) {
          uint2 o; o.x = pack2(oo[mi][4 * q], oo[mi][4 * q + 1]); o.y = pack2(oo[mi][4 * q + 2], oo[mi][4 * q + 3]);
          *(uint2*)(ob + 32 * mi + 8 * q) = o;
        }
    }
    __builtin_amdgcn_sched_barrier(0);
    {
      bf16x8 fa[2][2];
#pragma unroll
      for (int s = 0; s < 2; ++s) fa[0][s] = *(const bf16x8*)(sKd + fr * 72 + 16 * s + fh);
#pragma unroll
      for (int it = 0; it < 8; ++it) {
        if (it + 1 < 8) {
#pragma unroll
          for (int s = 0; s < 2; ++s)
            fa[(it + 1) & 1][s] = *(const bf16x8*)(sKd + (32 * ((it + 1) >> 1) + fr) * 72 + 32 * ((it + 1) & 1) + 16 * s + fh);
        }
        __builtin_amdgcn_sched_barrier(0);
        if ((it & 1) == 0) {
#pragma unroll
          for (int r = 0; r < 16; ++r) S[it >> 1][r] *= gl;
        }
#pragma unroll
        for (int s = 0; s < 2; ++s) S[it >> 1] = __builtin_amdgcn_mfma_f32_32x32x16_bf16(fa[it & 1][s], vb[it & 1][s], S[it >> 1], 0, 0, 0);
        __builtin_amdgcn_sched_barrier(0);
      }
    }
    GDN_ISSUE_U(nn);
  }
#undef GDN_ISSUE_A
#undef GDN_ISSUE_B
#undef GDN_ISSUE_U
}

__device__ __forceinline__ void gdn_post_item(const Params& p, int layer, u16* P, int b, int h, int n) {
  const int tid = tid_op();
  u16* sO = (u16*)smem_raw;
  const long row0 = (long)b * SEQ + n * 64;
  const float* gnp = p.gdn_norm + layer * 128;
  __syncthreads();
#pragma unroll
  for (int i = 0; i < 4; ++i) {
    const int ch = tid + 256 * i, r2 = ch >> 4, c = (ch & 15) * 8;
    const uint4 v = *(const uint4*)(P + (row0 + r2) * PC + C_CV + h * 128 + c);
    const int dvv = 2 * r2 + (c >> 6), tok = c & 63;
    sO[(tok + 0) * 136 + dvv] = (u16)(v.x & 0xffffu); sO[(tok + 1) * 136 + dvv] = (u16)(v.x >> 16);
    sO[(tok + 2) * 136 + dvv] = (u16)(v.y & 0xffffu); sO[(tok + 3) * 136 + dvv] = (u16)(v.y >> 16);
    sO[(tok + 4) * 136 + dvv] = (u16)(v.z & 0xffffu); sO[(tok + 5) * 136 + dvv] = (u16)(v.z >> 16);
    sO[(tok + 6) * 136 + dvv] = (u16)(v.w & 0xffffu); sO[(tok + 7) * 136 + dvv] = (u16)(v.w >> 16);
  }
  __syncthreads();
  const int r = tid >> 2, cq = (tid & 3) * 32;
  float ss = 0.f;
#pragma unroll
  for (int i = 0; i < 4; ++i) {
    const uint4 v = *(const uint4*)(sO + r * 136 + cq + 8 * i);
    ss += lo16(v.x) * lo16(v.x) + hi16(v.x) * hi16(v.x) + lo16(v.y) * lo16(v.y) + hi16(v.y) * hi16(v.y) +
          lo16(v.z) * lo16(v.z) + hi16(v.z) * hi16(v.z) + lo16(v.w) * lo16(v.w) + hi16(v.w) * hi16(v.w);
  }
  ss += __shfl_xor(ss, 1);
  ss += __shfl_xor(ss, 2);
  const float rs = rsqrtf(ss * (1.f / 128.f) + 1e-6f);
  u16* zp = P + (row0 + r) * PC + C_CZ + h * 128 + cq;
#pragma unroll
  for (int i = 0; i < 4; ++i) {
    const uint4 zz = *(const uint4*)(zp + 8 * i);
    const uint4 vv = *(const uint4*)(sO + r * 136 + cq + 8 * i);
    const float ov[8] = {lo16(vv.x), hi16(vv.x), lo16(vv.y), hi16(vv.y), lo16(vv.z), hi16(vv.z), lo16(vv.w), hi16(vv.w)};
    const float4 g0 = *(const float4*)(gnp + cq + 8 * i);
    const float4 g1 = *(const float4*)(gnp + cq + 8 * i + 4);
    const float z[8] = {lo16(zz.x), hi16(zz.x), lo16(zz.y), hi16(zz.y), lo16(zz.z), hi16(zz.z), lo16(zz.w), hi16(zz.w)};
    const float gg[8] = {g0.x, g0.y, g0.z, g0.w, g1.x, g1.y, g1.z, g1.w};
    float y[8];
#pragma unroll
    for (int e = 0; e < 8; ++e) y[e] = ov[e] * rs * gg[e] * (z[e] * sigmoidf_(z[e]));
    uint4 o; o.x = pack2(y[0], y[1]); o.y = pack2(y[2], y[3]); o.z = pack2(y[4], y[5]); o.w = pack2(y[6], y[7]);
    *(uint4*)(zp + 8 * i) = o;
  }
}

__device__ __forceinline__ void phase_mixers(const Params& p, int layer, int part) {
  u16* P = (u16*)(p.ws + OFF_R);
  __shared__ int s_item;
  if (part == 0) {
    unsigned* cnt = (unsigned*)(p.ws + OFF_CNT) + layer;
    for (;;) {
      __syncthreads();
      if (tid_op() == 0) s_item = (int)atomicAdd(cnt, 1u);
      __syncthreads();
      const int it = s_item;
      if (it >= 6144) break;
      if (it < 2048) {
        gdn_prep_item(p, P, it >> 10, (it >> 8) & 3, it & 255);
      } else if (it < 4096) {
        const int k = it - 2048;
        const int qb = 127 - (k >> 4), bh = k & 15;
        sb_item(P, bh >> 3, bh & 7, qb);
      } else {
        const int k = it - 4096;
        swa_item(p, layer, P, k >> 10, (k >> 3) & 127, k & 7);
      }
    }
  } else {
    if (bid_op() < 8) gdn_scan_item(p, P, bid_op() >> 2, bid_op() & 3);
    const int xcd = bid_op() & 7;
    unsigned* cnt = (unsigned*)(p.ws + OFF_CNT) + 8 + layer * 8 + xcd;
    const int nb_ = bid_op() - (int)(gridDim.x >> 1);
    if (gridDim.x > 256 && nb_ >= 0 && nb_ < 8) return;
    for (;;) {
      __syncthreads();
      if (tid_op() == 0) s_item = (int)atomicAdd(cnt, 1u);
      __syncthreads();
      const int idx = s_item;
      if (idx >= 512) break;
      const int L = (((idx >> 6) << 3) + xcd) * 64 + (idx & 63);
      int m, nq;
      tile_mn(L, 256, 16, m, nq);
      merge_tile(p, m, nq, 1);
    }
  }
}

__device__ __forceinline__ void phase_gdn_post(const Params& p, int layer) {
  u16* P = (u16*)(p.ws + OFF_R);
  for (int it = bid_op(); it < 2048; it += gridDim.x) gdn_post_item(p, layer, P, it >> 10, (it >> 8) & 3, it & 255);
}

__device__ __forceinline__ void phase_prep(const Params& p) {
  if (bid_op() == 0 && tid_op() < 32) ((unsigned*)(p.ws + OFF_CNT))[tid_op()] = 0u;
  for (int j = bid_op(); j < 4608; j += gridDim.x) transpose_job(p, j);
  rownorm_phase(p, 0, nullptr, nullptr, p.ln_mix_pre, 0);
}

constexpr int N_PHASES = 1 + 10 * DEPTH;

__global__ void __launch_bounds__(256, 2) mega(Params p, int ph_lo, int ph_hi) {
  cg::grid_group grid = cg::this_grid();
  int ph = 0;
#define STEP(CALL)                                   \
  {                                                  \
    if (ph >= ph_lo && ph < ph_hi) {                 \
      if (ph > ph_lo) grid.sync();                   \
      CALL;                                          \
    }                                                \
    ++ph;                                            \
  }
  STEP(phase_prep(p));
#pragma unroll 1
  for (int layer = 0; layer < DEPTH; ++layer) {
    const u16* WL = (const u16*)(p.ws + OFF_WT);
    STEP(phase_inproj(p, layer));
    STEP(phase_mixers(p, layer, 0));
    STEP(phase_mixers(p, layer, 1));
    STEP(phase_gdn_post(p, layer));
    STEP(phase_merge(p, layer));
    STEP(phase_gemm_f32((const u16*)(p.ws + OFF_M), DM, WL + W_OUT, DM, (u16*)(p.ws + OFF_OUTF)));
    STEP(rownorm_phase(p, 1, (const u16*)(p.ws + OFF_OUTF), p.ln_mix_post + layer * DM, p.ln_ffn_pre + layer * DM, -1));
    STEP(phase_up(p, layer));
    STEP(phase_gemm_f32((const u16*)(p.ws + OFF_ACT), DFF, WL + W_DOWN, DFF, (u16*)(p.ws + OFF_OUTF2)));
    if (layer + 1 < DEPTH) {
      STEP(for (int j = bid_op(); j < 4608; j += gridDim.x) transpose_job(p, (layer + 1) * 4608 + j);
           rownorm_phase(p, 1, (const u16*)(p.ws + OFF_OUTF2), p.ln_ffn_post + layer * DM, p.ln_mix_pre + (layer + 1) * DM, layer + 1));
    } else {
      STEP(rownorm_phase(p, 1, (const u16*)(p.ws + OFF_OUTF2), p.ln_ffn_post + layer * DM, nullptr, -1));
    }
  }
#undef STEP
}

extern "C" void kernel_launch(void* const* d_in, const int* in_sizes, int n_in, void* d_out, int out_size, void* d_ws,
                              size_t ws_size, hipStream_t stream) {
  (void)in_sizes; (void)n_in; (void)out_size;
  if (ws_size < WS_NEED) { fprintf(stderr, "workspace too small: %zu < %zu\n", ws_size, (size_t)WS_NEED); return; }
  Params p{};
  p.x = (const float*)d_in[0]; p.ln_mix_pre = (const float*)d_in[1]; p.w_in = (const float*)d_in[2];
  p.sw_sinks = (const float*)d_in[3]; p.gdn_conv = (const float*)d_in[4]; p.gdn_a_log = (const float*)d_in[5];
  p.gdn_dt_bias = (const float*)d_in[6]; p.gdn_norm = (const float*)d_in[7]; p.w_br[0] = (const float*)d_in[8];
  p.w_br[1] = (const float*)d_in[9]; p.w_br[2] = (const float*)d_in[10]; p.w_out = (const float*)d_in[11];
  p.ln_mix_post = (const float*)d_in[12]; p.ln_ffn_pre = (const float*)d_in[13]; p.w_up = (const float*)d_in[14];
  p.ffn_conv = (const float*)d_in[15]; p.w_down = (const float*)d_in[16]; p.ln_ffn_post = (const float*)d_in[17];
  p.out = (float*)d_out; p.ws = (unsigned char*)d_ws;
  static int grid_blocks = 0;
  if (!grid_blocks) {
    int dev = 0, cus = 0, per_cu = 0;
    hipGetDevice(&dev);
    hipDeviceGetAttribute(&cus, hipDeviceAttributeMultiprocessorCount, dev);
    hipOccupancyMaxActiveBlocksPerMultiprocessor(&per_cu, mega, 256, 0);
    if (per_cu < 1) per_cu = 1;
    if (per_cu > 2) per_cu = 2;
    grid_blocks = cus * per_cu;
  }
#if MULTI_LAUNCH
  for (int ph = 0; ph < N_PHASES; ++ph) {
    int lo = ph, hi = ph + 1;
    void* args[] = {&p, &lo, &hi};
    hipError_t e = hipLaunchCooperativeKernel((void*)mega, dim3(grid_blocks), dim3(256), args, 0, stream);
    if (e != hipSuccess) fprintf(stderr, "launch failed: %s (grid %d)\n", hipGetErrorString(e), grid_blocks);
  }
#else
  int lo = 0, hi = N_PHASES;
  void* args[] = {&p, &lo, &hi};
  hipError_t e = hipLaunchCooperativeKernel((void*)mega, dim3(grid_blocks), dim3(256), args, 0, stream);
  if (e != hipSuccess) fprintf(stderr, "cooperative launch failed: %s (grid %d)\n", hipGetErrorString(e), grid_blocks);
#endif
}
```

Measured before the change: 6.733 ms.

## Prefetch next GEMM tile across persistent loop and drop global-to-LDS GEMM paths

Splits the register-staged GEMM into a prefetch step and a main loop, so persistent tile loops in in-projection, output and FFN-up phases issue the next tile's first global loads before the current tile's epilogue. The direct global-to-LDS GEMM variants (gemm_glds, gemm_glds2) are removed and every GEMM now uses the register-staged path. Separately, the GDN scratch layout for U/O intermediates in the P buffer is rearranged so each lane writes and reads along rows, and the post-GDN transpose is updated to match. This hides tile-start latency but loses the glds paths, which may have been faster, and adds register pressure from holding prefetched data.

```diff
diff --git a/kernel.hip b/kernel.hip
--- a/kernel.hip
+++ b/kernel.hip
@@ -194,24 +194,47 @@
   }
 }
 
-template <int NJ, bool MASK = false>
-__device__ __forceinline__ void gemm_core(const u16* __restrict__ A, long lda, int grow0, int row_lo, int row_hi,
-                                          const u16* __restrict__ Bt, long ldb, int K, f32x16 (&acc)[2][NJ]) {
+template <int NJ>
+struct GemmPf {
+  v4u ra0[4], rb0[2 * NJ], ra1[4], rb1[2 * NJ], ra2[4], rb2[2 * NJ], ra3[4], rb3[2 * NJ];
+  const u16* apr[4];
+  const u16* bp;
+  long ldb;
+  int nk;
+  bool av[4];
+};
+template <int NJ>
+__device__ __forceinline__ void gemm_prefetch(GemmPf<NJ>& s, const u16* __restrict__ A, long lda, int grow0, int row_lo,
+                                              int row_hi, const u16* __restrict__ Bt, long ldb, int K) {
+  const int tid = tid_op();
+  const int srow = tid >> 3, sc = (tid & 7) * 8;
+  s.bp = Bt + (long)srow * ldb + sc;
+  s.ldb = ldb;
+  s.nk = K / 64;
+#pragma unroll
+  for (int i = 0; i < 4; ++i) {
+    const int gr = grow0 + srow + 32 * i;
+    s.av[i] = (gr >= row_lo) && (gr < row_hi);
+    s.apr[i] = A + (long)min(max(gr, row_lo), row_hi - 1) * lda + sc;
+  }
+#pragma unroll
+  for (int i = 0; i < 4; ++i) s.ra0[i] = *(const v4u*)(s.apr[i]);
+#pragma unroll
+  for (int i = 0; i < 2 * NJ; ++i) s.rb0[i] = *(const v4u*)(s.bp + (long)(32 * i) * ldb);
+}
+template <int NJ, bool MASK>
+__device__ __forceinline__ void gemm_main(GemmPf<NJ>& s, f32x16 (&acc)[2][NJ]) {
   const int tid = tid_op(), lane = tid & 63, wid = tid >> 6, wm = wid >> 1, wn = wid & 1;
   u16* sA = (u16*)smem_raw;
   u16* sB = sA + 2 * 128 * LDT;
   const int srow = tid >> 3, sc = (tid & 7) * 8;
-  v4u ra0[4], rb0[2 * NJ], ra1[4], rb1[2 * NJ], ra2[4], rb2[2 * NJ], ra3[4], rb3[2 * NJ];
-  const u16* bp = Bt + (long)srow * ldb + sc;
-  const u16* apr[4];
-  bool av[4];
-#pragma unroll
-  for (int i = 0; i < 4; ++i) {
-    const int gr = grow0 + srow + 32 * i;
-    av[i] = (gr >= row_lo) && (gr < row_hi);
-    apr[i] = A + (long)min(max(gr, row_lo), row_hi - 1) * lda + sc;
-  }
-  const int nk = K / 64;
+  v4u (&ra0)[4] = s.ra0; v4u (&rb0)[2 * NJ] = s.rb0; v4u (&ra1)[4] = s.ra1; v4u (&rb1)[2 * NJ] = s.rb1;
+  v4u (&ra2)[4] = s.ra2; v4u (&rb2)[2 * NJ] = s.rb2; v4u (&ra3)[4] = s.ra3; v4u (&rb3)[2 * NJ] = s.rb3;
+  const u16* (&apr)[4] = s.apr;
+  bool (&av)[4] = s.av;
+  const u16* bp = s.bp;
+  const long ldb = s.ldb;
+  const int nk = s.nk;
   const v4u zero4 = {0u, 0u, 0u, 0u};
 #define G_LOAD(RA, RB, KT)                                                                              \
   {                                                                                                     \
@@ -278,10 +301,9 @@
       }                                                                                                 \
     }                                                                                                   \
   }
-  __syncthreads();
-  G_LOAD(ra0, rb0, 0);
   G_LOAD(ra1, rb1, 1);
   G_LOAD(ra2, rb2, 2);
+  __syncthreads();
   G_STORE(ra0, rb0, 0);
   __syncthreads();
   const int fr = lane & 31, fh = (lane >> 5) * 8;
@@ -302,196 +324,14 @@
 #undef G_FRAGS
 }
 
-
-template <int NJ>
-__device__ __forceinline__ void gemm_glds(const u16* __restrict__ A, long lda, int grow0, const u16* __restrict__ Bt,
-                                          long ldb, int K, f32x16 (&acc)[2][NJ]) {
-  const int tid = tid_op(), lane = tid & 63, wid = tid >> 6, wm = wid >> 1, wn = wid & 1;
-  const int fr = lane & 31, h = lane >> 5;
-  unsigned char* sm = smem_raw;
-  constexpr int STG = 32768, BOFF = 16384;
-  const int lrow = tid >> 3, lcp = tid & 7, lsw = (lrow >> 1) & 7;
-  const u16* ag = A + (long)(grow0 + lrow) * lda + ((lcp ^ lsw) * 8);
-  const u16* bg = Bt + (long)lrow * ldb + ((lcp ^ lsw) * 8);
-  const int nk = K / 64;
-  const int fsw = (fr >> 1) & 7;
-  int foff[4];
-#pragma unroll
-  for (int ks = 0; ks < 4; ++ks) foff[ks] = ((2 * ks + h) ^ fsw) * 16;
-  const unsigned char* fA = sm + (wm * 64 + fr) * 128;
-  const unsigned char* fB = sm + BOFF + (wn * 32 * NJ + fr) * 128;
-#define L_ISSUE_A(STAGE, KT, I) \
-  __builtin_amdgcn_global_load_lds((const unsigned*)(ag + (long)(32 * (I)) * lda + (KT) * 64), \
-                                   (__attribute__((address_space(3))) unsigned*)(sm + (STAGE) * STG + (I) * 4096 + tid * 16), 16, 0, 0)
-#define L_ISSUE_B(STAGE, KT, I) \
-  __builtin_amdgcn_global_load_lds((const unsigned*)(bg + (long)(32 * (I)) * ldb + (KT) * 64), \
-                                   (__attribute__((address_space(3))) unsigned*)(sm + (STAGE) * STG + BOFF + (I) * 4096 + tid * 16), 16, 0, 0)
-#define L_FRAGS(ST, STAGE, KS)                                                                          \
-  {                                                                                                     \
-    _Pragma("unroll") for (int i = 0; i < 2; ++i)                                                       \
-      af[ST][i] = *(const bf16x8*)(fA + (STAGE) * STG + i * 32 * 128 + foff[KS]);                       \
-    _Pragma("unroll") for (int j = 0; j < NJ; ++j)                                                      \
-      bfr[ST][j] = *(const bf16x8*)(fB + (STAGE) * STG + j * 32 * 128 + foff[KS]);                      \
-  }
-  lds_barrier();
-#pragma unroll
-  for (int i = 0; i < 4; ++i) L_ISSUE_A(0, 0, i);
-#pragma unroll
-  for (int i = 0; i < 2 * NJ; ++i) L_ISSUE_B(0, 0, i);
-#pragma unroll
-  for (int i = 0; i < 4; ++i) L_ISSUE_A(1, 1, i);
-#pragma unroll
-  for (int i = 0; i < 2 * NJ; ++i) L_ISSUE_B(1, 1, i);
-  if (NJ == 2) asm volatile("s_waitcnt vmcnt(8)" ::: "memory");
-  else asm volatile("s_waitcnt vmcnt(6)" ::: "memory");
-  lds_barrier();
-  bf16x8 af[2][2], bfr[2][NJ];
-  L_FRAGS(0, 0, 0);
-  constexpr int NMF = 2 * NJ, NFR = 2 + NJ, NE = 4 + 2 * NJ;
-#define L_TILE(STAGE, KT)                                                                               \
-  {                                                                                                     \
-    const bool next_ = (KT) + 1 < nk;                                                                   \
-    const bool load2_ = (KT) + 2 < nk;                                                                  \
-    _Pragma("unroll") for (int ks = 0; ks < 4; ++ks) {                                                  \
-      if (ks == 3) {                                                                                    \
-        asm volatile("s_waitcnt vmcnt(0)" ::: "memory");     \
-        lds_barrier();                                                                                  \
-      }                                                                                                 \
-      _Pragma("unroll") for (int m = 0; m < NMF; ++m) {                                                 \
-        if (ks < 3) {                                                                                   \
-          _Pragma("unroll") for (int f = 0; f < NFR; ++f)                                               \
-            if ((f * NMF) / NFR == m) {                                                                 \
-              if (f < 2) af[(ks + 1) & 1][f] = *(const bf16x8*)(fA + (STAGE) * STG + f * 32 * 128 + foff[(ks + 1) & 3]); \
-              else bfr[(ks + 1) & 1][f - 2] = *(const bf16x8*)(fB + (STAGE) * STG + (f - 2) * 32 * 128 + foff[(ks + 1) & 3]); \
-            }                                                                                           \
-        } else {                                                                                        \
-          if (next_) {                                                                                  \
-            _Pragma("unroll") for (int f = 0; f < NFR; ++f)                                             \
-              if ((f * NMF) / NFR == m) {                                                               \
-                if (f < 2) af[0][f] = *(const bf16x8*)(fA + ((STAGE) ^ 1) * STG + f * 32 * 128 + foff[0]); \
-                else bfr[0][f - 2] = *(const bf16x8*)(fB + ((STAGE) ^ 1) * STG + (f - 2) * 32 * 128 + foff[0]); \
-              }                                                                                         \
-          }                                                                                             \
-          if (load2_) {                                                                                 \
-            _Pragma("unroll") for (int e = 0; e < NE; ++e)                                              \
-              if ((e * NMF) / NE == m) {                                                                \
-                if (e < 4) L_ISSUE_A(STAGE, (KT) + 2, e);                                               \
-                else L_ISSUE_B(STAGE, (KT) + 2, e - 4);                                                 \
-              }                                                                                         \
-          }                                                                                             \
-        }                                                                                               \
-        __builtin_amdgcn_sched_barrier(0);                                                              \
-        acc[m / NJ][m % NJ] = __builtin_amdgcn_mfma_f32_32x32x16_bf16(af[ks & 1][m / NJ], bfr[ks & 1][m % NJ], \
-                                                                       acc[m / NJ][m % NJ], 0, 0, 0);   \
-        __builtin_amdgcn_sched_barrier(0);                                                              \
-      }                                                                                                 \
-    }                                                                                                   \
-  }
-  for (int kt = 0; kt < nk; kt += 2) {
-    L_TILE(0, kt);
-    L_TILE(1, kt + 1);
-  }
-#undef L_ISSUE_A
-#undef L_ISSUE_B
-#undef L_FRAGS
-#undef L_TILE
-}
-
-
-template <int OFF>
-__device__ __forceinline__ bf16x8 lds_rd128(unsigned addr) {
-  bf16x8 r;
-  asm volatile("ds_read_b128 %0, %1 offset:%2" : "=v"(r) : "v"(addr), "n"(OFF));
-  return r;
-}
-template <int N>
-__device__ __forceinline__ void lgk_wait() { asm volatile("s_waitcnt lgkmcnt(%0)" ::"n"(N)); }
-
-__device__ __forceinline__ void gemm_glds2(const u16* __restrict__ A, long lda, int grow0, const u16* __restrict__ Bt,
-                                           long ldb, int K, f32x16 (&acc)[2][2]) {
-  const int tid = tid_op(), lane = tid & 63, wid = tid >> 6, wm = wid >> 1, wn = wid & 1;
-  const int fr = lane & 31, h = lane >> 5;
-  unsigned char* sm = smem_raw;
-  constexpr int STG = 32768, BOFF = 16384;
-  const int lrow = tid >> 3, lcp = tid & 7, lsw = (lrow >> 1) & 7;
-  const u16* ag = A + (long)(grow0 + lrow) * lda + ((lcp ^ lsw) * 8);
-  const u16* bg = Bt + (long)lrow * ldb + ((lcp ^ lsw) * 8);
-  const int nk = K / 64;
-  const int fsw = (fr >> 1) & 7;
-  const unsigned lbase = (unsigned)(unsigned long long)(__attribute__((address_space(3))) unsigned char*)smem_raw;
-  unsigned aA[4], aB[4];
-#pragma unroll
-  for (int ks = 0; ks < 4; ++ks) {
-    const unsigned fo = ((2 * ks + h) ^ fsw) * 16;
-    aA[ks] = lbase + (wm * 64 + fr) * 128 + fo;
-    aB[ks] = lbase + BOFF + (wn * 64 + fr) * 128 + fo;
-  }
-#define L_ISSUE_A(STAGE, KT, I) \
-  __builtin_amdgcn_global_load_lds((const unsigned*)(ag + (long)(32 * (I)) * lda + (KT) * 64), \
-                                   (__attribute__((address_space(3))) unsigned*)(sm + (STAGE) * STG + (I) * 4096 + tid * 16), 16, 0, 0)
-#define L_ISSUE_B(STAGE, KT, I) \
-  __builtin_amdgcn_global_load_lds((const unsigned*)(bg + (long)(32 * (I)) * ldb + (KT) * 64), \
-                                   (__attribute__((address_space(3))) unsigned*)(sm + (STAGE) * STG + BOFF + (I) * 4096 + tid * 16), 16, 0, 0)
-#define MF(I, J, AF, BF) acc[I][J] = __builtin_amdgcn_mfma_f32_32x32x16_bf16(AF, BF, acc[I][J], 0, 0, 0)
-#define SB0 __builtin_amdgcn_sched_barrier(0)
-  lds_barrier();
-#pragma unroll
-  for (int i = 0; i < 4; ++i) L_ISSUE_A(0, 0, i);
-#pragma unroll
-  for (int i = 0; i < 4; ++i) L_ISSUE_B(0, 0, i);
-#pragma unroll
-  for (int i = 0; i < 4; ++i) L_ISSUE_A(1, 1, i);
-#pragma unroll
-  for (int i = 0; i < 4; ++i) L_ISSUE_B(1, 1, i);
-  asm volatile("s_waitcnt vmcnt(8)" ::: "memory");
-  lds_barrier();
-  bf16x8 a0[2], b0[2], a1[2], b1[2];
-  a0[0] = lds_rd128<0>(aA[0]); a0[1] = lds_rd128<4096>(aA[0]);
-  b0[0] = lds_rd128<0>(aB[0]); b0[1] = lds_rd128<4096>(aB[0]);
-#define KSTEP(SOFF, KSN, CA, CB, NA, NB)                                      \
-  SB0; NA[0] = lds_rd128<SOFF>(aA[KSN]);          lgk_wait<1>(); SB0; MF(0, 0, CA[0], CB[0]); \
-  SB0; NA[1] = lds_rd128<SOFF + 4096>(aA[KSN]);   lgk_wait<2>(); SB0; MF(0, 1, CA[0], CB[1]); \
-  SB0; NB[0] = lds_rd128<SOFF>(aB[KSN]);          lgk_wait<3>(); SB0; MF(1, 0, CA[1], CB[0]); \
-  SB0; NB[1] = lds_rd128<SOFF + 4096>(aB[KSN]);   lgk_wait<4>(); SB0; MF(1, 1, CA[1], CB[1]); SB0;
-#define KLAST(STAGE, NOFF, KT)                                                                          \
-  asm volatile("s_waitcnt vmcnt(0)" ::: "memory");                                                      \
-  lds_barrier();                                                                                        \
-  SB0; if (next_) a0[0] = lds_rd128<NOFF>(aA[0]);                                                       \
-  if (load2_) { L_ISSUE_A(STAGE, (KT) + 2, 0); L_ISSUE_A(STAGE, (KT) + 2, 1); }                         \
-  SB0; MF(0, 0, a1[0], b1[0]);                                                                          \
-  SB0; if (next_) a0[1] = lds_rd128<NOFF + 4096>(aA[0]);                                                \
-  if (load2_) { L_ISSUE_A(STAGE, (KT) + 2, 2); L_ISSUE_A(STAGE, (KT) + 2, 3); }                         \
-  SB0; MF(0, 1, a1[0], b1[1]);                                                                          \
-  SB0; if (next_) b0[0] = lds_rd128<NOFF>(aB[0]);                                                       \
-  if (load2_) { L_ISSUE_B(STAGE, (KT) + 2, 0); L_ISSUE_B(STAGE, (KT) + 2, 1); }                         \
-  SB0; MF(1, 0, a1[1], b1[0]);                                                                          \
-  SB0; if (next_) b0[1] = lds_rd128<NOFF + 4096>(aB[0]);                                                \
-  if (load2_) { L_ISSUE_B(STAGE, (KT) + 2, 2); L_ISSUE_B(STAGE, (KT) + 2, 3); }                         \
-  SB0; MF(1, 1, a1[1], b1[1]); SB0;
-  for (int kt = 0; kt < nk; kt += 2) {
-    {
-      const bool next_ = true, load2_ = kt + 2 < nk;
-      KSTEP(0, 1, a0, b0, a1, b1)
-      KSTEP(0, 2, a1, b1, a0, b0)
-      KSTEP(0, 3, a0, b0, a1, b1)
-      KLAST(0, 32768, kt)
-    }
-    {
-      const bool next_ = kt + 2 < nk, load2_ = kt + 3 < nk;
-      KSTEP(32768, 1, a0, b0, a1, b1)
-      KSTEP(32768, 2, a1, b1, a0, b0)
-      KSTEP(32768, 3, a0, b0, a1, b1)
-      KLAST(1, 0, kt + 1)
-    }
-  }
-  lgk_wait<0>();
-#undef L_ISSUE_A
-#undef L_ISSUE_B
-#undef MF
-#undef SB0
-#undef KSTEP
-#undef KLAST
-}
+template <int NJ, bool MASK = false>
+__device__ __forceinline__ void gemm_core(const u16* __restrict__ A, long lda, int grow0, int row_lo, int row_hi,
+                                          const u16* __restrict__ Bt, long ldb, int K, f32x16 (&acc)[2][NJ]) {
+  GemmPf<NJ> s;
+  gemm_prefetch<NJ>(s, A, lda, grow0, row_lo, row_hi, Bt, ldb, K);
+  gemm_main<NJ, MASK>(s, acc);
+}
+
 
 template <int NJ>
 __device__ __forceinline__ void acc_zero(f32x16 (&acc)[2][NJ]) {
@@ -558,37 +398,52 @@
   m = 8 * band + (rem - n * R);
 }
 
+struct TileIP { int kind, grow0, row_lo, row_hi, ncol, nt; };
+__device__ __forceinline__ TileIP inproj_decode(int id) {
+  TileIP t;
+  if (id < 256 * 22) {
+    int m, nn;
+    tile_mn(id, 256, 22, m, nn);
+    t.kind = 0; t.grow0 = m * 128; t.row_lo = 0; t.row_hi = TT; t.nt = 0;
+    t.ncol = nn < 18 ? nn * 128 : 3840 + (nn - 18) * 128;
+  } else {
+    int mt, nt;
+    tile_mn(id - 256 * 22, 264, 12, mt, nt);
+    const int b = mt / 132, tt = mt % 132;
+    t.kind = 1; t.grow0 = b * SEQ + 125 * tt - 3; t.row_lo = b * SEQ; t.row_hi = (b + 1) * SEQ; t.nt = nt;
+    t.ncol = C_CQ + nt * 128;
+  }
+  return t;
+}
 __device__ __forceinline__ void phase_inproj(const Params& p, int layer) {
   const u16* H = (const u16*)(p.ws + OFF_H);
   const u16* W = (const u16*)(p.ws + OFF_WT) + W_IN;
   u16* P = (u16*)(p.ws + OFF_R);
-  const int tid = tid_op(), lane = tid & 63, wid = tid >> 6;
-  constexpr int N_PLAIN = 256 * 22, N_CONV = 264 * 12;
-  for (int kk = 0;; ++kk) {
-    const int id = xcd_linear(kk);
-    if (kk * (int)gridDim.x >= N_PLAIN + N_CONV) break;
-    if (id >= N_PLAIN + N_CONV) continue;
+  constexpr int N_ALL = 256 * 22 + 264 * 12;
+  GemmPf<2> pf;
+  int kk = 0;
+  int id = xcd_linear(0);
+  bool have = id < N_ALL;
+  TileIP t = inproj_decode(have ? id : 0);
+  if (have) gemm_prefetch<2>(pf, H, DM, t.grow0, t.row_lo, t.row_hi, W + (long)t.ncol * DM, DM, DM);
+  while (have) {
     f32x16 acc[2][2];
     acc_zero<2>(acc);
-    if (id < N_PLAIN) {
-      int m, nn;
-      tile_mn(id, 256, 22, m, nn);
-      const int ncol = nn < 18 ? nn * 128 : 3840 + (nn - 18) * 128;
-      gemm_glds2(H, DM, m * 128, W + (long)ncol * DM, DM, DM, acc);
-      acc_to_lds<2>(acc);
-      store_bf16_tile<128>(P + (long)(m * 128) * PC + ncol, PC);
+    const TileIP c = t;
+    if (c.grow0 >= c.row_lo && c.grow0 + 128 <= c.row_hi) gemm_main<2, false>(pf, acc);
+    else gemm_main<2, true>(pf, acc);
+    ++kk;
+    id = xcd_linear(kk);
+    have = id < N_ALL;
+    t = inproj_decode(have ? id : 0);
+    if (have) gemm_prefetch<2>(pf, H, DM, t.grow0, t.row_lo, t.row_hi, W + (long)t.ncol * DM, DM, DM);
+    acc_to_lds<2>(acc);
+    if (c.kind == 0) {
+      store_bf16_tile<128>(P + (long)c.grow0 * PC + c.ncol, PC);
     } else {
-      int mt, nt;
-      tile_mn(id - N_PLAIN, 264, 12, mt, nt);
-      const int b = mt / 132, tt = mt % 132;
-      const int grow0 = b * SEQ + 125 * tt - 3;
-      const int row_lo = b * SEQ, row_hi = (b + 1) * SEQ;
-      const int ncol = C_CQ + nt * 128;
-      if (grow0 >= row_lo && grow0 + 128 <= row_hi) gemm_glds2(H, DM, grow0, W + (long)ncol * DM, DM, DM, acc);
-      else gemm_core<2, true>(H, DM, grow0, row_lo, row_hi, W + (long)ncol * DM, DM, DM, acc);
-      acc_to_lds<2>(acc);
+      const int tid = tid_op(), lane = tid & 63, wid = tid >> 6;
       const float* sC = (const float*)smem_raw;
-      const float* cw = p.gdn_conv + (long)layer * 4 * 1536 + nt * 128 + 2 * lane;
+      const float* cw = p.gdn_conv + (long)layer * 4 * 1536 + c.nt * 128 + 2 * lane;
       const float2 w0 = *(const float2*)(cw), w1 = *(const float2*)(cw + 1536), w2 = *(const float2*)(cw + 2 * 1536),
                    w3 = *(const float2*)(cw + 3 * 1536);
       const int rs = 3 + 32 * wid, re = min(rs + 32, 128);
@@ -601,13 +456,13 @@
         float yb = w0.y * x0.y + w1.y * x1.y + w2.y * x2.y + w3.y * x3.y;
         ya = ya * sigmoidf_(ya);
         yb = yb * sigmoidf_(yb);
-        if (nt < 8) {
+        if (c.nt < 8) {
           const float ss = wave_sum(ya * ya + yb * yb);
           const float sc = rsqrtf(ss + 1e-6f);
           ya *= sc; yb *= sc;
         }
-        const int gr = grow0 + r;
-        if (gr < row_hi) *(unsigned*)(P + (long)gr * PC + ncol + 2 * lane) = pack2(ya, yb);
+        const int gr = c.grow0 + r;
+        if (gr < c.row_hi) *(unsigned*)(P + (long)gr * PC + c.ncol + 2 * lane) = pack2(ya, yb);
         x0 = x1; x1 = x2; x2 = x3;
       }
     }
@@ -693,18 +548,28 @@
 }
 
 __device__ __forceinline__ void phase_gemm_f32(const u16* A, long lda, const u16* Wt, int K, u16* C) {
-  for (int kk = 0;; ++kk) {
-    const int id = xcd_linear(kk);
-    if (kk * (int)gridDim.x >= 256 * 8) break;
-    if (id >= 256 * 8) continue;
-    int m, nq;
+  GemmPf<2> pf;
+  int kk = 0, m = 0, nq = 0;
+  int id = xcd_linear(0);
+  bool have = id < 256 * 8;
+  if (have) {
     tile_mn(id, 256, 8, m, nq);
-    const int n0 = nq * 128;
+    gemm_prefetch<2>(pf, A, lda, m * 128, 0, TT, Wt + (long)(nq * 128) * K, K, K);
+  }
+  while (have) {
     f32x16 acc[2][2];
     acc_zero<2>(acc);
-    gemm_glds2(A, lda, m * 128, Wt + (long)n0 * K, K, K, acc);
+    gemm_main<2, false>(pf, acc);
+    const int cm = m, cn = nq;
+    ++kk;
+    id = xcd_linear(kk);
+    have = id < 256 * 8;
+    if (have) {
+      tile_mn(id, 256, 8, m, nq);
+      gemm_prefetch<2>(pf, A, lda, m * 128, 0, TT, Wt + (long)(nq * 128) * K, K, K);
+    }
     acc_to_lds<2>(acc);
-    store_bf16_tile<128>(C + (long)(m * 128) * DM + n0, DM);
+    store_bf16_tile<128>(C + (long)(cm * 128) * DM + cn * 128, DM);
   }
 }
 
@@ -712,24 +577,35 @@
   const u16* H = (const u16*)(p.ws + OFF_H);
   const u16* W = (const u16*)(p.ws + OFF_WT) + W_UP;
   u16* ACT = (u16*)(p.ws + OFF_ACT);
-  const int tid = tid_op();
-  for (int kk = 0;; ++kk) {
-    const int id = xcd_linear(kk);
-    if (kk * (int)gridDim.x >= 262 * 44) break;
-    if (id >= 262 * 44) continue;
-    int mt, nb;
+  GemmPf<2> pf;
+  int kk = 0, mt = 0, nb = 0;
+  int id = xcd_linear(0);
+  bool have = id < 262 * 44;
+  if (have) {
     tile_mn(id, 262, 44, mt, nb);
     const int b = mt / 131, tt = mt % 131;
-    const int grow0 = b * SEQ + 126 * tt - 2;
-    const int row_lo = b * SEQ, row_hi = (b + 1) * SEQ;
+    gemm_prefetch<2>(pf, H, DM, b * SEQ + 126 * tt - 2, b * SEQ, (b + 1) * SEQ, W + (long)(nb * 128) * DM, DM, DM);
+  }
+  while (have) {
     f32x16 acc[2][2];
     acc_zero<2>(acc);
-    if (grow0 >= row_lo && grow0 + 128 <= row_hi) gemm_glds2(H, DM, grow0, W + (long)(nb * 128) * DM, DM, DM, acc);
-    else gemm_core<2, true>(H, DM, grow0, row_lo, row_hi, W + (long)(nb * 128) * DM, DM, DM, acc);
+    const int cb = mt / 131, ctt = mt % 131, cnb = nb;
+    const int grow0 = cb * SEQ + 126 * ctt - 2, row_lo = cb * SEQ, row_hi = (cb + 1) * SEQ;
+    if (grow0 >= row_lo && grow0 + 128 <= row_hi) gemm_main<2, false>(pf, acc);
+    else gemm_main<2, true>(pf, acc);
+    ++kk;
+    id = xcd_linear(kk);
+    have = id < 262 * 44;
+    if (have) {
+      tile_mn(id, 262, 44, mt, nb);
+      const int b = mt / 131, tt = mt % 131;
+      gemm_prefetch<2>(pf, H, DM, b * SEQ + 126 * tt - 2, b * SEQ, (b + 1) * SEQ, W + (long)(nb * 128) * DM, DM, DM);
+    }
     acc_to_lds<2>(acc);
+    const int tid = tid_op();
     const float* sC = (const float*)smem_raw;
     const int c = tid & 63, rg = tid >> 6;
-    const float* fc = p.ffn_conv + (long)layer * 3 * 5632 + nb * 64 + c;
+    const float* fc = p.ffn_conv + (long)layer * 3 * 5632 + cnb * 64 + c;
     const float g0 = fc[0], g1 = fc[5632], g2 = fc[2 * 5632];
     const float u0 = fc[DFF], u1 = fc[5632 + DFF], u2 = fc[2 * 5632 + DFF];
     const int rs = 2 + 32 * rg, re = min(rs + 32, 128);
@@ -742,7 +618,7 @@
       const float t = 0.7978845608028654f * (fg + 0.044715f * fg * fg * fg);
       const float ge = fg / (1.f + __expf(-2.f * t));
       const int gr = grow0 + r;
-      if (gr < row_hi) ACT[(long)gr * DFF + nb * 64 + c] = f2bf(ge * fu);
+      if (gr < row_hi) ACT[(long)gr * DFF + cnb * 64 + c] = f2bf(ge * fu);
       ga = gb; gb = gc; ua = ub; ub = uc;
     }
   }
@@ -1095,13 +971,13 @@
   u16* sWs = sQ;
   {
     const int dv = 32 * wid + fr;
-    u16* ub = P + (row0 + (dv >> 1)) * PC + C_CV + h * 128 + (dv & 1) * 64;
+    u16* ub = P + (row0 + h5 * 4 + wid) * PC + C_CV + h * 128 + fr * 4;
 #pragma unroll
     for (int mi = 0; mi < 2; ++mi) {
 #pragma unroll
       for (int q = 0; q < 4; ++q) {
         uint2 o; o.x = pack2(ua[mi][4 * q], ua[mi][4 * q + 1]); o.y = pack2(ua[mi][4 * q + 2], ua[mi][4 * q + 3]);
-        *(uint2*)(ub + 32 * mi + 8 * q + 4 * h5) = o;
+        *(uint2*)(ub + (long)((mi * 4 + q) * 8) * PC) = o;
       }
 #pragma unroll
       for (int r = 0; r < 16; ++r) {
@@ -1152,8 +1028,8 @@
   }
 #define GDN_ISSUE_U(NN)                                                                               \
   {                                                                                                   \
-    const u16* ub = P + ((long)b * SEQ + (NN) * 64 + (dv >> 1)) * PC + C_CV + h * 128 + (dv & 1) * 64 + 4 * h5; \
-    _Pragma("unroll") for (int i = 0; i < 8; ++i) ru[i] = *(const v2u*)(ub + 8 * i);                  \
+    const u16* ub = P + ((long)b * SEQ + (NN) * 64 + h5 * 4 + wid) * PC + C_CV + h * 128 + fr * 4;     \
+    _Pragma("unroll") for (int i = 0; i < 8; ++i) ru[i] = *(const v2u*)(ub + (long)(i * 8) * PC);     \
   }
   {
     const int tid = tid0, lane = tid & 63, wid = tid >> 6, fr = lane & 31, h5 = lane >> 5, dv = 32 * wid + fr;
@@ -1265,13 +1141,13 @@
         }
         __builtin_amdgcn_sched_barrier(0);
       }
-      u16* ob = P + (row0 + (dv >> 1)) * PC + C_CV + h * 128 + (dv & 1) * 64 + 4 * h5;
+      u16* ob = P + (row0 + h5 * 4 + wid) * PC + C_CV + h * 128 + fr * 4;
 #pragma unroll
       for (int mi = 0; mi < 2; ++mi)
 #pragma unroll
         for (int q = 0; q < 4; ++q) {
           uint2 o; o.x = pack2(oo[mi][4 * q], oo[mi][4 * q + 1]); o.y = pack2(oo[mi][4 * q + 2], oo[mi][4 * q + 3]);
-          *(uint2*)(ob + 32 * mi + 8 * q) = o;
+          *(uint2*)(ob + (long)((mi * 4 + q) * 8) * PC) = o;
         }
     }
     __builtin_amdgcn_sched_barrier(0);
@@ -1313,11 +1189,12 @@
   for (int i = 0; i < 4; ++i) {
     const int ch = tid + 256 * i, r2 = ch >> 4, c = (ch & 15) * 8;
     const uint4 v = *(const uint4*)(P + (row0 + r2) * PC + C_CV + h * 128 + c);
-    const int dvv = 2 * r2 + (c >> 6), tok = c & 63;
+    const int g = r2 >> 2, dvv = 32 * (r2 & 3) + (c >> 2);
+    const int tok = 32 * (g >> 3) + 8 * ((g >> 1) & 3) + 4 * (g & 1);
     sO[(tok + 0) * 136 + dvv] = (u16)(v.x & 0xffffu); sO[(tok + 1) * 136 + dvv] = (u16)(v.x >> 16);
     sO[(tok + 2) * 136 + dvv] = (u16)(v.y & 0xffffu); sO[(tok + 3) * 136 + dvv] = (u16)(v.y >> 16);
-    sO[(tok + 4) * 136 + dvv] = (u16)(v.z & 0xffffu); sO[(tok + 5) * 136 + dvv] = (u16)(v.z >> 16);
-    sO[(tok + 6) * 136 + dvv] = (u16)(v.w & 0xffffu); sO[(tok + 7) * 136 + dvv] = (u16)(v.w >> 16);
+    sO[(tok + 0) * 136 + dvv + 1] = (u16)(v.z & 0xffffu); sO[(tok + 1) * 136 + dvv + 1] = (u16)(v.z >> 16);
+    sO[(tok + 2) * 136 + dvv + 1] = (u16)(v.w & 0xffffu); sO[(tok + 3) * 136 + dvv + 1] = (u16)(v.w >> 16);
   }
   __syncthreads();
   const int r = tid >> 2, cq = (tid & 3) * 32;
```

New measurement: 6.308 ms. 1.07x faster.
